# Optimization experiments

Hardware: AMD Instinct MI355X
Metric: run time of the kernel (lower is better)

Reference implementation:

```python
"""Hybrid streaming-encoder residual block (DEPTH layers) with two parallel linear-attention mixers.

Per layer:
  h = RMSNorm(x)
  one combined input projection of h -> Gated DeltaNet q/k/v/z/beta/a | GLA q/k/v/r/low-rank gate | two branch gates
  branch A: Gated DeltaNet (short causal conv + SiLU on q/k/v, L2-normed q/k, per-head decay, chunked delta rule)
  branch B: GLA (low-rank data-dependent per-key-channel decay, chunked)
  m = sigmoid(gA) * (oA @ P_A) + sigmoid(gB) * (oB @ P_B);  x = x + m @ W_out
  x = x + ConvGLU(RMSNorm(x))  (gate path passes a width-3 causal depthwise conv before SiLU)
Final RMSNorm.

Inputs: x (BATCH, SEQ, D_MODEL) float32 plus per-layer parameters stacked on a leading DEPTH axis.
Output: (BATCH, SEQ, D_MODEL).
"""
import math
import jax, jax.numpy as jnp
from jax import lax
import numpy as np

D_MODEL = 4096
BATCH = 4
SEQ = 2048
DEPTH = 1

CHUNK = 64
DN_HEADS = 16
DN_DK = 128
DN_DV = 128
DN_CONV = 4
DN_KEY = DN_HEADS * DN_DK
DN_VAL = DN_HEADS * DN_DV
DN_QKV = 2 * DN_KEY + DN_VAL
GLA_HEADS = 8
GLA_DK = 128
GLA_DV = 256
GLA_KEY = GLA_HEADS * GLA_DK
GLA_VAL = GLA_HEADS * GLA_DV
GLA_RANK = 16
GLA_TAU = 16
GLA_BLOCK = 16
D_FF = 11008
FFN_CONV = 3
EPS = 1e-6
IN_SIZES = (DN_QKV, DN_VAL, DN_HEADS, DN_HEADS, GLA_KEY, GLA_KEY, GLA_VAL, GLA_VAL, GLA_RANK, D_MODEL, D_MODEL)
IN_COLS = DN_QKV + DN_VAL + 2 * DN_HEADS + 2 * GLA_KEY + 2 * GLA_VAL + GLA_RANK + 2 * D_MODEL


def rms_norm(x, w):
    xf = x.astype(jnp.float32)
    y = xf * lax.rsqrt(jnp.mean(xf * xf, axis=-1, keepdims=True) + EPS)
    return (y * w.astype(jnp.float32)).astype(x.dtype)


def gated_rms_norm(o, w, z):
    of = o.astype(jnp.float32)
    y = of * lax.rsqrt(jnp.mean(of * of, axis=-1, keepdims=True) + EPS)
    return y * w.astype(jnp.float32) * jax.nn.silu(z.astype(jnp.float32))


def l2_norm(x):
    return x * lax.rsqrt(jnp.sum(x * x, axis=-1, keepdims=True) + EPS)


def causal_dwconv(x, w):
    K = w.shape[0]
    T = x.shape[1]
    xp = jnp.pad(x, ((0, 0), (K - 1, 0), (0, 0)))
    y = xp[:, 0:T, :] * w[0]
    for i in range(1, K):
        y = y + xp[:, i:i + T, :] * w[i]
    return y


def gated_deltanet_chunked(q, k, v, beta, g):
    Bsz, T, H, dk = q.shape
    dv = v.shape[-1]
    N = T // CHUNK

    def chunks(t):
        return t.reshape(Bsz, N, CHUNK, H, t.shape[-1]).transpose(1, 0, 3, 2, 4)

    q = chunks(q) * (DN_DK ** -0.5)
    k = chunks(k)
    v = chunks(v)
    beta = chunks(beta[..., None])[..., 0]
    g = chunks(g[..., None])[..., 0]
    b = jnp.cumsum(g, axis=-1)
    tril = jnp.tril(jnp.ones((CHUNK, CHUNK), bool))
    decay = jnp.exp(jnp.where(tril, b[..., :, None] - b[..., None, :], -jnp.inf))
    k_beta = k * beta[..., None]
    a = jnp.einsum('nbhid,nbhjd->nbhij', k_beta, k) * decay
    eye = jnp.broadcast_to(jnp.eye(CHUNK, dtype=jnp.float32), a.shape)
    t_inv = lax.linalg.triangular_solve(a, eye, left_side=True, lower=True, unit_diagonal=True)
    w = t_inv @ (k_beta * jnp.exp(b)[..., None])
    u = t_inv @ (v * beta[..., None])
    att = jnp.einsum('nbhid,nbhjd->nbhij', q, k) * decay

    def step(S, c):
        qc, kc, uc, wc, attc, bc = c
        v_new = uc - wc @ S
        o = (qc * jnp.exp(bc)[..., None]) @ S + attc @ v_new
        b_last = bc[..., -1:]
        S = jnp.exp(b_last)[..., None] * S + jnp.einsum('bhcd,bhce->bhde', kc * jnp.exp(b_last - bc)[..., None], v_new)
        return S, o

    S0 = jnp.zeros((Bsz, H, dk, dv), jnp.float32)
    _, o = lax.scan(step, S0, (q, k, u, w, att, b))
    return o.transpose(1, 0, 3, 2, 4).reshape(Bsz, T, H, dv)


def gla_chunked(q, k, v, gk):
    Bsz, T, H, dk = q.shape
    dv = v.shape[-1]
    N = T // GLA_BLOCK

    def blocks(t):
        return t.reshape(Bsz, N, GLA_BLOCK, H, t.shape[-1]).transpose(1, 0, 3, 2, 4)

    causal = jnp.tril(jnp.ones((GLA_BLOCK, GLA_BLOCK), bool))[:, :, None]

    def step(S, blk):
        qb, kb, vb, gb = blk
        b = jnp.cumsum(gb, axis=2)
        diff = jnp.where(causal, b[:, :, :, None, :] - b[:, :, None, :, :], -jnp.inf)
        att = jnp.sum(qb[:, :, :, None, :] * kb[:, :, None, :, :] * jnp.exp(diff), axis=-1)
        o = jnp.einsum('bhid,bhde->bhie', qb * jnp.exp(b), S) + jnp.einsum('bhij,bhje->bhie', att, vb)
        b_last = b[:, :, -1:, :]
        S = jnp.exp(b_last[:, :, 0, :, None]) * S + jnp.einsum('bhjd,bhje->bhde', kb * jnp.exp(b_last - b), vb)
        return S, o

    S0 = jnp.zeros((Bsz, H, dk, dv), jnp.float32)
    _, o = lax.scan(step, S0, (blocks(q * (GLA_DK ** -0.5)), blocks(k), blocks(v), blocks(gk)))
    return o.transpose(1, 0, 3, 2, 4).reshape(Bsz, T, H, dv)


def mixer_sublayer(x, norm_w, w_in, dn_conv_w, dn_a_log, dn_dt_bias, dn_norm_w,
                   gla_w_alpha2, gla_b_alpha, gla_norm_w, w_branch_dn, w_branch_gla, w_out):
    Bsz, T, _ = x.shape
    f32 = jnp.float32
    h = rms_norm(x, norm_w)
    proj = h @ w_in
    split_at = list(np.cumsum(IN_SIZES)[:-1])
    (dn_qkv, dn_z, dn_b, dn_a, gl_q, gl_k, gl_v, gl_r, gl_lr, gate_dn, gate_gla) = jnp.split(proj, split_at, axis=-1)

    qkv = jax.nn.silu(causal_dwconv(dn_qkv, dn_conv_w)).astype(f32)
    dq, dk, dv = jnp.split(qkv, [DN_KEY, 2 * DN_KEY], axis=-1)
    dq = l2_norm(dq.reshape(Bsz, T, DN_HEADS, DN_DK))
    dk = l2_norm(dk.reshape(Bsz, T, DN_HEADS, DN_DK))
    dv = dv.reshape(Bsz, T, DN_HEADS, DN_DV)
    beta = jax.nn.sigmoid(dn_b.astype(f32))
    g = -jnp.exp(dn_a_log.astype(f32)) * jax.nn.softplus(dn_a.astype(f32) + dn_dt_bias.astype(f32))
    o_dn = gated_deltanet_chunked(dq, dk, dv, beta, g)
    o_dn = gated_rms_norm(o_dn, dn_norm_w, dn_z.reshape(Bsz, T, DN_HEADS, DN_DV))
    o_dn = o_dn.reshape(Bsz, T, DN_VAL).astype(x.dtype)

    gq = gl_q.astype(f32).reshape(Bsz, T, GLA_HEADS, GLA_DK)
    gk_ = gl_k.astype(f32).reshape(Bsz, T, GLA_HEADS, GLA_DK)
    gv = gl_v.astype(f32).reshape(Bsz, T, GLA_HEADS, GLA_DV)
    log_alpha = jax.nn.log_sigmoid((gl_lr @ gla_w_alpha2 + gla_b_alpha).astype(f32)) / GLA_TAU
    log_alpha = log_alpha.reshape(Bsz, T, GLA_HEADS, GLA_DK)
    o_gla = gla_chunked(gq, gk_, gv, log_alpha)
    o_gla = gated_rms_norm(o_gla, gla_norm_w, gl_r.reshape(Bsz, T, GLA_HEADS, GLA_DV))
    o_gla = o_gla.reshape(Bsz, T, GLA_VAL).astype(x.dtype)

    merged = jax.nn.sigmoid(gate_dn) * (o_dn @ w_branch_dn) + jax.nn.sigmoid(gate_gla) * (o_gla @ w_branch_gla)
    return x + merged @ w_out


def ffn_sublayer(x, norm_w, w_ffn_in, ffn_conv_w, ffn_conv_b, w_ffn_out):
    h = rms_norm(x, norm_w)
    gate, up = jnp.split(h @ w_ffn_in, 2, axis=-1)
    gate = causal_dwconv(gate, ffn_conv_w) + ffn_conv_b
    return x + (jax.nn.silu(gate) * up) @ w_ffn_out


def setup_inputs(seed: int = 0) -> dict:
    key = jax.random.key(seed)
    ks = jax.random.split(key, 20)
    f32 = jnp.float32
    L = DEPTH

    def nrm(k, shape, scale):
        return jax.random.normal(k, shape, f32) * scale

    x = jax.random.normal(ks[0], (BATCH, SEQ, D_MODEL), f32)
    norm_mix_w = 1.0 + nrm(ks[1], (L, D_MODEL), 0.01)
    w_in = nrm(ks[2], (L, D_MODEL, IN_COLS), D_MODEL ** -0.5)
    dn_conv_w = nrm(ks[3], (L, DN_CONV, DN_QKV), DN_CONV ** -0.5)
    dn_a_log = jnp.log(jax.random.uniform(ks[4], (L, DN_HEADS), f32, 1.0, 16.0))
    dt = jnp.exp(jax.random.uniform(ks[5], (L, DN_HEADS), f32, math.log(1e-3), math.log(1e-1)))
    dn_dt_bias = dt + jnp.log(-jnp.expm1(-dt))
    dn_norm_w = 1.0 + nrm(ks[6], (L, DN_DV), 0.01)
    gla_w_alpha2 = nrm(ks[7], (L, GLA_RANK, GLA_KEY), GLA_RANK ** -0.5)
    gla_b_alpha = nrm(ks[8], (L, GLA_KEY), 0.01)
    gla_norm_w = 1.0 + nrm(ks[9], (L, GLA_DV), 0.01)
    w_branch_dn = nrm(ks[10], (L, DN_VAL, D_MODEL), DN_VAL ** -0.5)
    w_branch_gla = nrm(ks[11], (L, GLA_VAL, D_MODEL), GLA_VAL ** -0.5)
    w_out = nrm(ks[12], (L, D_MODEL, D_MODEL), D_MODEL ** -0.5)
    norm_ffn_w = 1.0 + nrm(ks[13], (L, D_MODEL), 0.01)
    w_ffn_in = nrm(ks[14], (L, D_MODEL, 2 * D_FF), D_MODEL ** -0.5)
    ffn_conv_w = nrm(ks[15], (L, FFN_CONV, D_FF), FFN_CONV ** -0.5)
    ffn_conv_b = nrm(ks[16], (L, D_FF), 0.01)
    w_ffn_out = nrm(ks[17], (L, D_FF, D_MODEL), D_FF ** -0.5)
    norm_final_w = 1.0 + nrm(ks[18], (D_MODEL,), 0.01)
    return {'x': x, 'norm_mix_w': norm_mix_w, 'w_in': w_in, 'dn_conv_w': dn_conv_w,
            'dn_a_log': dn_a_log, 'dn_dt_bias': dn_dt_bias, 'dn_norm_w': dn_norm_w,
            'gla_w_alpha2': gla_w_alpha2, 'gla_b_alpha': gla_b_alpha, 'gla_norm_w': gla_norm_w,
            'w_branch_dn': w_branch_dn, 'w_branch_gla': w_branch_gla, 'w_out': w_out,
            'norm_ffn_w': norm_ffn_w, 'w_ffn_in': w_ffn_in, 'ffn_conv_w': ffn_conv_w,
            'ffn_conv_b': ffn_conv_b, 'w_ffn_out': w_ffn_out, 'norm_final_w': norm_final_w}


def reference(x, norm_mix_w, w_in, dn_conv_w, dn_a_log, dn_dt_bias, dn_norm_w,
              gla_w_alpha2, gla_b_alpha, gla_norm_w, w_branch_dn, w_branch_gla, w_out,
              norm_ffn_w, w_ffn_in, ffn_conv_w, ffn_conv_b, w_ffn_out, norm_final_w):
    for l in range(DEPTH):
        x = mixer_sublayer(x, norm_mix_w[l], w_in[l], dn_conv_w[l], dn_a_log[l], dn_dt_bias[l], dn_norm_w[l],
                           gla_w_alpha2[l], gla_b_alpha[l], gla_norm_w[l], w_branch_dn[l], w_branch_gla[l], w_out[l])
        x = ffn_sublayer(x, norm_ffn_w[l], w_ffn_in[l], ffn_conv_w[l], ffn_conv_b[l], w_ffn_out[l])
    return rms_norm(x, norm_final_w)
```

## Files before the change

### kernel.hip

```cpp
#define MK_ONE_LAUNCH 1
#include <hip/hip_runtime.h>
#include <cstdio>
#include <cstdint>
namespace pg8 {
#define PG8_LAS __attribute__((address_space(3)))
typedef unsigned short bf16_t;
typedef short bf16x8 __attribute__((ext_vector_type(8)));
typedef float f32x4 __attribute__((ext_vector_type(4)));
typedef unsigned u32x4 __attribute__((ext_vector_type(4)));
constexpr int BM = 256, BK = 64, HALF = 128, HTB = HALF * BK * 2  , STAGE_BYTES = 8 * HTB, NXCD = 8, WGM = 8;

__host__ __device__ __forceinline__ int lds_byte(int r, int c) { const int st = (r >> 4) * 2 + (c >> 5), rr = r & 15, cc = c & 31, ob = rr * 64 + cc * 2; return st * 1024 + (ob ^ (((ob >> 9) & 1) << 5)); }
__host__ __device__ __forceinline__ void stage_rc(int b, int& R, int& C) { const int st = b / 1024, sb = b % 1024, swz = sb ^ (((sb >> 9) & 1) << 5); R = (st >> 1) * 16 + swz / 64; C = (st & 1) * 32 + (swz % 64) / 2; }
__host__ __device__ __forceinline__ int perm32(int rho) { const int n = rho >> 4, i = rho & 15; return 8 * (i >> 2) + 4 * n + (i & 3); }

struct Unit { int pm, pn; };
struct Gemm { const bf16_t* A; const bf16_t* Bt; int M, N, K; };

struct StaticOrder {
    int nM, nN, nwg, G, c;
    __host__ __device__ void init(int M, int N, int G_, int c_) { nM = M / BM; nN = N / BM; nwg = nM * nN; G = G_; c = c_; }
    __host__ __device__ bool next(int i, Unit& u) const {
        const long L = (long)i * G + c; if (L >= nwg) return false;
        int wgid = (int)L; { const int q = nwg / NXCD, r = nwg % NXCD, xcd = wgid % NXCD, off = wgid / NXCD; wgid = (xcd < r ? xcd * (q + 1) : r * (q + 1) + (xcd - r) * q) + off; }
        const int nig = WGM * nN, gid = wgid / nig, fm = gid * WGM, gsz = (nM - fm) < WGM ? (nM - fm) : WGM;
        u.pm = fm + ((wgid % nig) % gsz); u.pn = (wgid % nig) / gsz; return true;
    }
    __device__ __forceinline__ void a_ready(const Unit&) const {}
    __device__ __forceinline__ void done(const Unit&) const {}
};

__device__ __forceinline__ unsigned cvt_pk_bf16(float lo, float hi) { unsigned r; asm volatile("v_cvt_pk_bf16_f32 %0, %1, %2" : "=v"(r) : "v"(lo), "v"(hi)); return r; }
__device__ __forceinline__ float bf_lo(unsigned w) { return __uint_as_float(w << 16); }
__device__ __forceinline__ float bf_hi(unsigned w) { return __uint_as_float(w & 0xffff0000u); }
__device__ __forceinline__ float sigm(float x) { return __builtin_amdgcn_rcpf(1.0f + __expf(-x)); }
template <int N> __device__ __forceinline__ float dpp_shr(float old, float x) { return __int_as_float(__builtin_amdgcn_update_dpp(__float_as_int(old), __float_as_int(x), 0x110 + N, 0xf, 0xf, false)); }
template <int N> __device__ __forceinline__ float dpp_shl(float x) { return __int_as_float(__builtin_amdgcn_update_dpp(0, __float_as_int(x), 0x100 + N, 0xf, 0xf, true)); }
#define PG8_DPP_SHR(old, x, n) dpp_shr<n>((old), (x))
#define PG8_DPP_SHL(x, n) dpp_shl<n>((x))
enum { EPI_BF16 = 0, EPI_BRA = 1, EPI_BRB = 2, EPI_RES = 3 };
template <int MODE> struct Epi {
    static constexpr bool PERM = true, AFTER_DRAIN = false;
    bf16_t* Ob; int ldo; float* Of; int ldf; const float* R; int ldr; const bf16_t* Gt; int ldg;
    __device__ __forceinline__ void operator()(const f32x4 (&acc)[2][2][4][2], const Unit& u, int wr, int wc, int fr, int fq) const {
        const int row0 = u.pm * BM + wr * 64 + fr, col0 = u.pn * BM + wc * 32 + 8 * fq;
#pragma unroll
        for (int ai = 0; ai < 2; ++ai)
#pragma unroll
            for (int m = 0; m < 4; ++m) { const size_t row = (size_t)(row0 + ai * HALF + m * 16);
#pragma unroll
                for (int bj = 0; bj < 2; ++bj) { const int col = col0 + bj * HALF; f32x4 v0 = acc[ai][bj][m][0], v1 = acc[ai][bj][m][1];
                    if (MODE == EPI_BRA || MODE == EPI_BRB) { const u32x4 g = *(const u32x4*)(Gt + row * ldg + col);
                        v0[0] *= sigm(bf_lo(g.x)); v0[1] *= sigm(bf_hi(g.x)); v0[2] *= sigm(bf_lo(g.y)); v0[3] *= sigm(bf_hi(g.y));
                        v1[0] *= sigm(bf_lo(g.z)); v1[1] *= sigm(bf_hi(g.z)); v1[2] *= sigm(bf_lo(g.w)); v1[3] *= sigm(bf_hi(g.w)); }
                    if (MODE == EPI_BRB) { const float* t = Of + row * ldf + col; v0 += *(const f32x4*)t; v1 += *(const f32x4*)(t + 4); }
                    if (MODE == EPI_RES) { const float* t = R + row * ldr + col; v0 += *(const f32x4*)t; v1 += *(const f32x4*)(t + 4); }
                    if (MODE == EPI_BF16 || MODE == EPI_BRB) { u32x4 w; w.x = cvt_pk_bf16(v0[0], v0[1]); w.y = cvt_pk_bf16(v0[2], v0[3]); w.z = cvt_pk_bf16(v1[0], v1[1]); w.w = cvt_pk_bf16(v1[2], v1[3]);
                        *(u32x4*)(Ob + row * ldo + col) = w; }
                    else { float* o = Of + row * ldf + col; *(f32x4*)o = v0; *(f32x4*)(o + 4) = v1; } }
                asm volatile("" ::: "memory"); }
    }
};

struct EpiRes2 {
    static constexpr bool PERM = true, AFTER_DRAIN = false;
    float* X1; bf16_t* Xb; const float* R; int ld; unsigned long long* ssq;
    __device__ __forceinline__ void operator()(const f32x4 (&acc)[2][2][4][2], const Unit& u, int wr, int wc, int fr, int fq) const {
        const int row0 = u.pm * BM + wr * 64 + fr, col0 = u.pn * BM + wc * 32 + 8 * fq;
#pragma unroll
        for (int ai = 0; ai < 2; ++ai)
#pragma unroll
            for (int m = 0; m < 4; ++m) { const size_t row = (size_t)(row0 + ai * HALF + m * 16); float ss = 0.f;
#pragma unroll
                for (int bj = 0; bj < 2; ++bj) { const int col = col0 + bj * HALF; const float* t = R + row * ld + col;
                    const f32x4 v0 = acc[ai][bj][m][0] + *(const f32x4*)t, v1 = acc[ai][bj][m][1] + *(const f32x4*)(t + 4);
                    float* o = X1 + row * ld + col; *(f32x4*)o = v0; *(f32x4*)(o + 4) = v1;
                    u32x4 w; w.x = cvt_pk_bf16(v0[0], v0[1]); w.y = cvt_pk_bf16(v0[2], v0[3]); w.z = cvt_pk_bf16(v1[0], v1[1]); w.w = cvt_pk_bf16(v1[2], v1[3]);
                    *(u32x4*)(Xb + row * ld + col) = w;
                    ss += (v0[0] * v0[0] + v0[1] * v0[1]) + (v0[2] * v0[2] + v0[3] * v0[3]) + (v1[0] * v1[0] + v1[1] * v1[1]) + (v1[2] * v1[2] + v1[3] * v1[3]); }
                ss += __shfl_xor(ss, 16); ss += __shfl_xor(ss, 32);
                if (fq == 0) atomicAdd(ssq + row, (unsigned long long)(ss * 16777216.0f + 0.5f));
                asm volatile("" ::: "memory"); }
    }
};

struct EpiGlu {
    static constexpr bool PERM = true, AFTER_DRAIN = false;
    bf16_t* HID; int ldh; const float* cw; const float* cb; int nch; float* GTAIL; float* GHEAD; float* UHEAD; PG8_LAS float* xl; const unsigned long long* ssq;
    __device__ __forceinline__ void operator()(f32x4 (&acc)[2][2][4][2], const Unit& u, int wr, int wc, int fr, int fq) const {
        const int ch0 = u.pn * 128 + wc * 32 + 8 * fq;
#pragma unroll
        for (int ai = 0; ai < 2; ++ai)
#pragma unroll
            for (int m = 0; m < 4; ++m) { const float rs = 1.0f / sqrtf((float)ssq[u.pm * BM + ai * HALF + wr * 64 + m * 16 + fr] * (1.0f / (16777216.0f * 4096.0f)) + 1e-6f);
#pragma unroll
                for (int bj = 0; bj < 2; ++bj) { acc[ai][bj][m][0] *= rs; acc[ai][bj][m][1] *= rs; } }
        if (fr >= 14) {
#pragma unroll
            for (int ai = 0; ai < 2; ++ai) { PG8_LAS float* d = xl + ((wr * 4 + wc) * 2 + ai) * 64 + (fr - 14) * 32 + 8 * fq; *(PG8_LAS f32x4*)d = acc[ai][0][3][0]; *(PG8_LAS f32x4*)(d + 4) = acc[ai][0][3][1]; }
        }
        asm volatile("s_waitcnt lgkmcnt(0)" ::: "memory"); __builtin_amdgcn_s_barrier(); asm volatile("" ::: "memory");
        f32x4 w[3][2], bb[2];
#pragma unroll
        for (int k = 0; k < 3; ++k) { w[k][0] = *(const f32x4*)(cw + (size_t)k * nch + ch0); w[k][1] = *(const f32x4*)(cw + (size_t)k * nch + ch0 + 4); }
        bb[0] = *(const f32x4*)(cb + ch0); bb[1] = *(const f32x4*)(cb + ch0 + 4);
#pragma unroll
        for (int ai = 0; ai < 2; ++ai) {
            f32x4 p1[2], p2[2];
            { f32x4 t0 = (f32x4){0.f, 0.f, 0.f, 0.f}, t1 = t0;
              if (!(ai == 0 && wr == 0)) { const int pwr = wr ^ 1, pai = (wr == 1) ? ai : ai - 1; const PG8_LAS float* sp = xl + ((pwr * 4 + wc) * 2 + pai) * 64 + (fr & 1) * 32 + 8 * fq; t0 = *(const PG8_LAS f32x4*)sp; t1 = *(const PG8_LAS f32x4*)(sp + 4); }
#pragma unroll
              for (int j = 0; j < 4; ++j) { p1[0][j] = PG8_DPP_SHL(t0[j], 15); p1[1][j] = PG8_DPP_SHL(t1[j], 15); p2[0][j] = PG8_DPP_SHL(t0[j], 14); p2[1][j] = PG8_DPP_SHL(t1[j], 14); } }
#pragma unroll
            for (int m = 0; m < 4; ++m) {
                const size_t row = (size_t)(u.pm * BM + ai * HALF + wr * 64 + m * 16 + fr);
                f32x4 hv[2];
#pragma unroll
                for (int n = 0; n < 2; ++n)
#pragma unroll
                    for (int j = 0; j < 4; ++j) { const float g = acc[ai][0][m][n][j];
                        const float g1 = PG8_DPP_SHR(p1[n][j], g, 1), g2 = PG8_DPP_SHR(p2[n][j], g, 2);
                        p1[n][j] = PG8_DPP_SHL(g, 15); p2[n][j] = PG8_DPP_SHL(g, 14);
                        const float y = bb[n][j] + w[0][n][j] * g2 + w[1][n][j] * g1 + w[2][n][j] * g;
                        hv[n][j] = y * __builtin_amdgcn_rcpf(1.0f + __expf(-y)) * acc[ai][1][m][n][j]; }
                u32x4 o; o.x = cvt_pk_bf16(hv[0][0], hv[0][1]); o.y = cvt_pk_bf16(hv[0][2], hv[0][3]); o.z = cvt_pk_bf16(hv[1][0], hv[1][1]); o.w = cvt_pk_bf16(hv[1][2], hv[1][3]);
                *(u32x4*)(HID + row * ldh + ch0) = o;
            }
        }
        if (wr == 0 && fr < 2) { float* g = GHEAD + ((size_t)u.pm * 2 + fr) * nch + ch0; float* q = UHEAD + ((size_t)u.pm * 2 + fr) * nch + ch0;
            *(f32x4*)g = acc[0][0][0][0]; *(f32x4*)(g + 4) = acc[0][0][0][1]; *(f32x4*)q = acc[0][1][0][0]; *(f32x4*)(q + 4) = acc[0][1][0][1]; }
        if (wr == 1 && fr >= 14) { float* g = GTAIL + ((size_t)u.pm * 2 + (fr - 14)) * nch + ch0; *(f32x4*)g = acc[1][0][3][0]; *(f32x4*)(g + 4) = acc[1][0][3][1]; }
    }
};

template <class Epi, class Sched, bool ALIGN_EPI = false, bool SP2 = false>
__device__ __forceinline__ void gemm_phase(PG8_LAS unsigned char* lds, const Gemm g, const Sched& S, const Epi& E) {
    const int tid = threadIdx.x, wid = __builtin_amdgcn_readfirstlane(tid >> 6), lane = tid & 63, wr = wid >> 2, wc = wid & 3, fr = lane & 15, fq = lane >> 4;
    const int K = g.K, nt = K / BK;
    unsigned voffA[2], voffB[2];
#pragma unroll
    for (int i = 0; i < 2; ++i) { int R, C; stage_rc(tid * 16 + i * 8192, R, C); const int Rb = Epi::PERM ? ((R & ~31) + perm32(R & 31)) : R;
        voffA[i] = (unsigned)(R * K + C) * 2u; voffB[i] = (unsigned)(Rb * K + C) * 2u; }
    const size_t kstep = (size_t)(BK * 2);
    const size_t hstep = (size_t)HALF * K * 2;
    const size_t tstep = 2 * hstep;
    const unsigned ldsw = (unsigned)wid * 1024u;
    const int aoff = lds_byte(wr * 64 + fr, fq * 8), boff = lds_byte(wc * 32 + fr, fq * 8);
#define PG8_SA(b, h) (((b) * 2 + (h)) * HTB)
#define PG8_SB(b, h) ((4 + (b) * 2 + (h)) * HTB)
#define PG8_STAGE(bufoff, gbase, voff) do { _Pragma("unroll") for (int _i = 0; _i < 2; ++_i) \
        __builtin_amdgcn_global_load_lds((const unsigned*)((const char*)(gbase) + (voff)[_i]), (PG8_LAS unsigned*)(lds + (bufoff) + ldsw + _i * 8192), 16, 0, 0); } while (0)
#define PG8_LDA(dst, b, h) do { _Pragma("unroll") for (int m = 0; m < 4; ++m) _Pragma("unroll") for (int k = 0; k < 2; ++k) dst[m][k] = *(const PG8_LAS bf16x8*)(lds + PG8_SA(b, h) + aoff + m * 2048 + k * 1024); } while (0)
#define PG8_LDB(dst, b, h) do { _Pragma("unroll") for (int n = 0; n < 2; ++n) _Pragma("unroll") for (int k = 0; k < 2; ++k) dst[n][k] = *(const PG8_LAS bf16x8*)(lds + PG8_SB(b, h) + boff + n * 2048 + k * 1024); } while (0)
#define PG8_MMA(ai, bj, At, Bt) do { __builtin_amdgcn_s_setprio(1); _Pragma("unroll") for (int m = 0; m < 4; ++m) _Pragma("unroll") for (int n = 0; n < 2; ++n) _Pragma("unroll") for (int k = 0; k < 2; ++k) \
        acc[ai][bj][m][n] = __builtin_amdgcn_mfma_f32_16x16x32_bf16(Bt[n][k], At[m][k], acc[ai][bj][m][n], 0, 0, 0); __builtin_amdgcn_s_setprio(0); } while (0)
#define PG8_WAIT_V(n) asm volatile("s_waitcnt vmcnt(" #n ")" ::: "memory")
#define PG8_WAIT_L(n) asm volatile("s_waitcnt lgkmcnt(" #n ")" ::: "memory")
#define PG8_BAR __builtin_amdgcn_s_barrier()
#define PG8_SCHED __builtin_amdgcn_sched_barrier(0)
    Unit cur, nxt; int ui = 0;
    if (!S.next(0, cur)) return;
    f32x4 acc[2][2][4][2];
#pragma unroll
    for (int a = 0; a < 2; ++a)
#pragma unroll
        for (int b = 0; b < 2; ++b)
#pragma unroll
            for (int m = 0; m < 4; ++m)
#pragma unroll
                for (int n = 0; n < 2; ++n) acc[a][b][m][n] = (f32x4){0.f, 0.f, 0.f, 0.f};
    bf16x8 At[4][2], B0[2][2], B1[2][2];
    const char* cA = (const char*)g.A + (size_t)cur.pm * tstep; const char* cB = (const char*)g.Bt + (size_t)cur.pn * tstep;
    S.a_ready(cur);
    if constexpr (SP2) {
        PG8_STAGE(PG8_SB(0, 0), cB, voffB); PG8_STAGE(PG8_SB(0, 1), cB + hstep, voffB); PG8_STAGE(PG8_SA(0, 0), cA, voffA); PG8_STAGE(PG8_SA(0, 1), cA + hstep, voffA);
        if (wr == 1) PG8_BAR;
        PG8_WAIT_V(2); PG8_BAR;
        PG8_STAGE(PG8_SB(1, 0), cB + kstep, voffB); PG8_STAGE(PG8_SA(1, 0), cA + kstep, voffA); PG8_STAGE(PG8_SB(1, 1), cB + hstep + kstep, voffB);
        PG8_WAIT_V(6); PG8_BAR;
    } else {
        PG8_STAGE(PG8_SB(0, 0), cB, voffB); PG8_STAGE(PG8_SA(0, 0), cA, voffA); PG8_STAGE(PG8_SB(0, 1), cB + hstep, voffB); PG8_STAGE(PG8_SA(0, 1), cA + hstep, voffA);
        if (wr == 1) PG8_BAR;
        PG8_WAIT_V(4); PG8_BAR;
        PG8_STAGE(PG8_SB(1, 0), cB + kstep, voffB); PG8_STAGE(PG8_SA(1, 0), cA + kstep, voffA); PG8_STAGE(PG8_SB(1, 1), cB + hstep + kstep, voffB);
        PG8_WAIT_V(6); PG8_BAR;
    }
    for (;;) {
        const bool has_next = S.next(ui + 1, nxt);
        const char* nA = has_next ? (const char*)g.A + (size_t)nxt.pm * tstep : cA; const char* nB = has_next ? (const char*)g.Bt + (size_t)nxt.pn * tstep : cB;
        for (int t = 0; t < nt; t += 2) {
            const bool last = (t == nt - 2);
            const char* a1 = cA + (size_t)(t + 1) * kstep;
            const char* a2 = last ? nA : cA + (size_t)(t + 2) * kstep; const char* b2 = last ? nB : cB + (size_t)(t + 2) * kstep;
            const char* a3 = a2 + kstep; const char* b3 = b2 + kstep;
            if (last && has_next) S.a_ready(nxt);
            if constexpr (SP2) {
            PG8_LDB(B0, 0, 0); PG8_LDB(B1, 0, 1); PG8_SCHED; PG8_LDA(At, 0, 0); PG8_STAGE(PG8_SA(1, 1), a1 + hstep, voffA);
            PG8_WAIT_V(8); PG8_WAIT_L(0); PG8_BAR; PG8_MMA(0, 0, At, B0); PG8_MMA(0, 1, At, B1); PG8_BAR; PG8_SCHED;
            PG8_LDA(At, 0, 1); PG8_STAGE(PG8_SB(0, 0), b2, voffB); PG8_STAGE(PG8_SB(0, 1), b2 + hstep, voffB); PG8_STAGE(PG8_SA(0, 0), a2, voffA);
            PG8_WAIT_V(8); PG8_WAIT_L(0); PG8_BAR; PG8_MMA(1, 0, At, B0); PG8_MMA(1, 1, At, B1); PG8_BAR; PG8_SCHED;
            PG8_LDB(B0, 1, 0); PG8_LDB(B1, 1, 1); PG8_SCHED; PG8_LDA(At, 1, 0); PG8_STAGE(PG8_SA(0, 1), a2 + hstep, voffA);
            PG8_WAIT_V(8); PG8_WAIT_L(0); PG8_BAR; PG8_MMA(0, 0, At, B0); PG8_MMA(0, 1, At, B1); PG8_BAR; PG8_SCHED;
            PG8_LDA(At, 1, 1); PG8_STAGE(PG8_SB(1, 0), b3, voffB); PG8_STAGE(PG8_SB(1, 1), b3 + hstep, voffB); PG8_STAGE(PG8_SA(1, 0), a3, voffA);
            PG8_WAIT_V(8); PG8_WAIT_L(0); PG8_BAR; PG8_MMA(1, 0, At, B0); PG8_MMA(1, 1, At, B1); PG8_BAR; PG8_SCHED;
            } else {
            PG8_LDB(B0, 0, 0); PG8_SCHED; PG8_LDA(At, 0, 0); PG8_STAGE(PG8_SA(1, 1), a1 + hstep, voffA);
            PG8_WAIT_L(8); PG8_BAR; PG8_WAIT_L(0); PG8_MMA(0, 0, At, B0); PG8_BAR; PG8_SCHED;
            PG8_LDB(B1, 0, 1); PG8_STAGE(PG8_SB(0, 0), b2, voffB);
            PG8_BAR; PG8_WAIT_L(0); PG8_MMA(0, 1, At, B1); PG8_BAR;
            PG8_LDA(At, 0, 1); PG8_STAGE(PG8_SA(0, 0), a2, voffA);
            PG8_BAR; PG8_WAIT_L(0); PG8_MMA(1, 0, At, B0); PG8_BAR; PG8_SCHED;
            PG8_STAGE(PG8_SB(0, 1), b2 + hstep, voffB);
            PG8_WAIT_V(6); PG8_BAR; PG8_MMA(1, 1, At, B1); PG8_BAR;
            PG8_LDB(B0, 1, 0); PG8_SCHED; PG8_LDA(At, 1, 0); PG8_STAGE(PG8_SA(0, 1), a2 + hstep, voffA);
            PG8_WAIT_L(8); PG8_BAR; PG8_WAIT_L(0); PG8_MMA(0, 0, At, B0); PG8_BAR; PG8_SCHED;
            PG8_LDB(B1, 1, 1); PG8_STAGE(PG8_SB(1, 0), b3, voffB);
            PG8_BAR; PG8_WAIT_L(0); PG8_MMA(0, 1, At, B1); PG8_BAR;
            PG8_LDA(At, 1, 1); PG8_STAGE(PG8_SA(1, 0), a3, voffA);
            PG8_BAR; PG8_WAIT_L(0); PG8_MMA(1, 0, At, B0); PG8_BAR; PG8_SCHED;
            PG8_STAGE(PG8_SB(1, 1), b3 + hstep, voffB);
            PG8_WAIT_V(6); PG8_BAR; PG8_MMA(1, 1, At, B1); PG8_BAR;
            }
        }
        if constexpr (ALIGN_EPI) { if (wr == 0) PG8_BAR; }
        if constexpr (!Epi::AFTER_DRAIN) { E(acc, cur, wr, wc, fr, fq); S.done(cur); }
        if (!has_next) break;
#pragma unroll
        for (int a = 0; a < 2; ++a)
#pragma unroll
            for (int b = 0; b < 2; ++b)
#pragma unroll
                for (int m = 0; m < 4; ++m)
#pragma unroll
                    for (int n = 0; n < 2; ++n) acc[a][b][m][n] = (f32x4){0.f, 0.f, 0.f, 0.f};
        cur = nxt; cA = nA; cB = nB; ++ui;
        if constexpr (ALIGN_EPI) { if (wr == 1) PG8_BAR; }
    }
    PG8_WAIT_V(0);
    if constexpr (!ALIGN_EPI) { if (wr == 0) PG8_BAR; }
    PG8_BAR;
    if constexpr (Epi::AFTER_DRAIN) { E.fused(acc, cur, wr, wc, fr, fq, lds, wid, lane); S.done(cur); }
#undef PG8_SA
#undef PG8_SB
#undef PG8_STAGE
#undef PG8_LDA
#undef PG8_LDB
#undef PG8_MMA
#undef PG8_WAIT_V
#undef PG8_WAIT_L
#undef PG8_BAR
#undef PG8_SCHED
}
}

constexpr int NWAVES = 8;
constexpr int BATCH = 4, SEQ = 2048, D = 4096, M = BATCH * SEQ;
constexpr int DN_H = 16, DN_DK = 128, DN_DV = 128, DN_KEY = 2048, DN_VAL = 2048, DN_QKV = 6144;
constexpr int GL_H = 8, GL_DK = 128, GL_DV = 256, GL_KEY = 1024, GL_VAL = 2048, GL_RANK = 16;
constexpr int DFF = 11008, IN_COLS = 22576;
constexpr float EPS = 1e-6f;
constexpr int PN = 22528;
constexpr int PC_QKV = 0, PC_Z = 6144, PC_GQ = 8192, PC_GK = 9216, PC_GV = 10240, PC_GR = 12288, PC_GATE_DN = 14336, PC_GATE_GLA = 18432;
constexpr int PSM = 64;
constexpr int NGU = 2 * DFF;

constexpr size_t MiB = 1u << 20;
constexpr size_t WS_CTL = 0, CTL_ZERO_BYTES = 1 * MiB;
constexpr size_t WS_WIN = 1 * MiB, WS_WSM = 177 * MiB, WS_WBDN = 178 * MiB, WS_WBGLA = 194 * MiB, WS_WOUT = 210 * MiB, WS_WFIN = 242 * MiB, WS_WFOUT = 414 * MiB;
constexpr size_t WS_H = 500 * MiB, WS_PROJ = 564 * MiB, WS_PSMALL = 916 * MiB;
constexpr size_t WS_DW = 918 * MiB, WS_DQE = 950 * MiB, WS_DKT = 982 * MiB, WS_DAT = 1014 * MiB, WS_DU = 1030 * MiB, WS_DDL = 1094 * MiB;
constexpr size_t WS_GQE = 1096 * MiB, WS_GKT = 1112 * MiB, WS_GAT = 1128 * MiB, WS_GVT = 1136 * MiB, WS_GDL = 1168 * MiB;
constexpr size_t WS_EK = 1170 * MiB;
constexpr size_t WS_QF = 918 * MiB, WS_KF = 982 * MiB, WS_VF = 1046 * MiB, WS_BETA = 1094 * MiB, WS_G = WS_BETA + 512 * 1024;
constexpr size_t WS_ODN = 1208 * MiB, WS_OGLA = 1272 * MiB, WS_ONDN = 1336 * MiB, WS_ONGLA = 1368 * MiB, WS_END = 1400 * MiB;
constexpr size_t WS_TMP = 918 * MiB, WS_MERGED = 1046 * MiB, WS_X1 = 1110 * MiB, WS_GU = WS_PROJ, WS_HID = WS_WIN;
static_assert(WS_WIN + (size_t)PN * D * 2 <= WS_WSM && WS_WFIN + (size_t)NGU * D * 2 <= WS_WFOUT && WS_WFOUT + (size_t)D * DFF * 2 <= WS_H, "ws map (weights)");
static_assert(WS_PROJ + (size_t)M * PN * 2 <= WS_PSMALL && WS_GU + (size_t)M * NGU * 2 <= WS_PSMALL && WS_HID + (size_t)M * DFF * 2 <= WS_WSM, "ws map (activations)");
static_assert(WS_X1 + (size_t)M * D * 4 <= WS_ONDN, "ws map (x1)");
constexpr size_t WS_GTAIL = WS_MERGED, WS_GHEAD = WS_MERGED + 4 * MiB, WS_UHEAD = WS_MERGED + 8 * MiB;
constexpr size_t WS_SSQ = WS_CTL + 256 * 1024;
constexpr int CW_BAR = 4096;

constexpr int RING_OFF = 0, RING_BYTES = 131072;
constexpr int LDSCTL_OFF = RING_BYTES, MISC_OFF = LDSCTL_OFF + 320;
constexpr int PTR_OFF = LDSCTL_OFF + 512;
constexpr int XL_OFF = LDSCTL_OFF + 1024;
constexpr int LDS_BYTES = 147456;

#define GAS __attribute__((address_space(1)))
#define LAS __attribute__((address_space(3)))
typedef unsigned short bf16;
typedef unsigned v4u __attribute__((ext_vector_type(4)));
typedef unsigned v2u __attribute__((ext_vector_type(2)));
typedef float f32x4 __attribute__((ext_vector_type(4)));
typedef float f32x2 __attribute__((ext_vector_type(2)));
typedef short bf16x8 __attribute__((ext_vector_type(8)));
typedef GAS unsigned gu32;
#define RLX_AGENT __ATOMIC_RELAXED, __HIP_MEMORY_SCOPE_AGENT
#define LDS_WAIT() asm volatile("s_waitcnt lgkmcnt(0)" ::: "memory")
#define VM_WAIT() asm volatile("s_waitcnt vmcnt(0)" ::: "memory")
__device__ __forceinline__ unsigned f2bf(float f) { unsigned u = __builtin_bit_cast(unsigned, f); return (u + 0x7fffu + ((u >> 16) & 1u)) >> 16; }
__device__ __forceinline__ unsigned pk2(float lo, float hi) { return f2bf(lo) | (f2bf(hi) << 16); }
__device__ __forceinline__ float bflo(unsigned w) { return __uint_as_float(w << 16); }
__device__ __forceinline__ float bfhi(unsigned w) { return __uint_as_float(w & 0xffff0000u); }
__device__ __forceinline__ float bf1(bf16 b) { return __uint_as_float((unsigned)b << 16); }
__device__ __forceinline__ float sigmoid_f(float x) { return 1.0f / (1.0f + expf(-x)); }
__device__ __forceinline__ float silu_f(float x) { return x / (1.0f + expf(-x)); }
__device__ __forceinline__ float softplus_f(float x) { return fmaxf(x, 0.f) + log1pf(expf(-fabsf(x))); }
__device__ __forceinline__ float logsigmoid_f(float x) { return fminf(x, 0.f) - log1pf(expf(-fabsf(x))); }
__device__ __forceinline__ float wave_sum(float v) {
#pragma unroll
    for (int o = 1; o < 64; o <<= 1) v += __shfl_xor(v, o);
    return v;
}

#define XB_TMO      128
#define XB_XCNT(j)  (256  + 64 * (j))
#define XB_XSUB(j)  (1280 + 64 * (j))
#define XB_XGEN(j)  (2304 + 64 * (j))
#define XB_TOP      3328
#define XB_TOPGEN   3392
#define XCD_BAR_WORDS 3456
#define XB_SPIN_CAP (1u << 18)

__device__ __forceinline__ unsigned xb_ld(unsigned* p)              { return __hip_atomic_load(p, __ATOMIC_RELAXED, __HIP_MEMORY_SCOPE_AGENT); }
__device__ __forceinline__ unsigned xb_add(unsigned* p, unsigned v) { return __hip_atomic_fetch_add(p, v, __ATOMIC_RELAXED, __HIP_MEMORY_SCOPE_AGENT); }
__device__ __forceinline__ unsigned xb_xcc_id() { return (unsigned)__builtin_amdgcn_s_getreg((3 << 11) | 20) & 0xFu; }
#define XB_SPIN(cond, bar) do { unsigned _sp = 0; while (cond) { __builtin_amdgcn_s_sleep(1); \
    if ((++_sp & 255u) == 0u) { if (xb_ld(&(bar)[XB_TMO])) break; if (_sp > XB_SPIN_CAP) { atomicAdd(&(bar)[XB_TMO], 1u); break; } } } } while (0)

struct XcdBarrier {
    unsigned* bar; unsigned x;
    volatile LAS unsigned* st;
};

__device__ __forceinline__ XcdBarrier xcd_barrier_post(unsigned* bar, volatile LAS unsigned* st) {
    XcdBarrier b; b.bar = bar; b.x = xb_xcc_id(); b.st = st;
    if (threadIdx.x == 0) (void)xb_add(&bar[XB_XCNT(b.x)], 1u);
    return b;
}
__device__ __forceinline__ void xcd_barrier_complete(unsigned* bar, unsigned x, unsigned& nloc, unsigned& nx) {
    const unsigned G = gridDim.x * gridDim.y * gridDim.z;
    unsigned sum, cnt, mine, sp = 0u;
    for (;;) {
        sum = 0u; cnt = 0u; mine = 0u;
#pragma unroll
        for (unsigned j = 0; j < 16; ++j) { const unsigned c = xb_ld(&bar[XB_XCNT(j)]); sum += c; cnt += (c > 0u) ? 1u : 0u; mine = (j == x) ? c : mine; }
        if (sum == G) break;
        __builtin_amdgcn_s_sleep(1);
        if ((++sp & 255u) == 0u) { if (xb_ld(&bar[XB_TMO])) break; if (sp > XB_SPIN_CAP) { atomicAdd(&bar[XB_TMO], 1u); break; } }
    }
    nloc = mine > 0u ? mine : 1u; nx = cnt > 0u ? cnt : 1u;
}

__device__ __forceinline__ void xcd_barrier(const XcdBarrier& b) {
    asm volatile("s_waitcnt vmcnt(0)" ::: "memory");
    __syncthreads();
    if (threadIdx.x == 0) {
        unsigned* bar = b.bar;
        __builtin_amdgcn_s_waitcnt(0);
        unsigned nloc = b.st[0], nx = b.st[1];
        if (nloc == 0u) { xcd_barrier_complete(bar, b.x, nloc, nx); b.st[0] = nloc; b.st[1] = nx; }
        const unsigned old = xb_add(&bar[XB_XSUB(b.x)], 1u);
        const unsigned gen = old / nloc;
        if (old + 1u == (gen + 1u) * nloc) {
            __builtin_amdgcn_fence(__ATOMIC_RELEASE, "agent");
            asm volatile("s_waitcnt vmcnt(0)" ::: "memory");
            const unsigned og = xb_add(&bar[XB_TOP], 1u);
            const unsigned tg = og / nx;
            if (og + 1u == (tg + 1u) * nx) xb_add(&bar[XB_TOPGEN], 1u);
            else XB_SPIN(xb_ld(&bar[XB_TOPGEN]) == tg, bar);
            __builtin_amdgcn_fence(__ATOMIC_ACQUIRE, "agent");
            xb_add(&bar[XB_XGEN(b.x)], 1u);
            asm volatile("s_waitcnt vmcnt(0)" ::: "memory");
        } else {
            XB_SPIN(xb_ld(&bar[XB_XGEN(b.x)]) == gen, bar);
            __builtin_amdgcn_fence(__ATOMIC_ACQUIRE, "agent");
            asm volatile("s_waitcnt vmcnt(0)" ::: "memory");
        }
    }
    __syncthreads();
}

struct Frame {
    LAS unsigned char* lds;
    volatile LAS unsigned* MISC;
    gu32* ctl;
    int tid, lane, wave;
    int vcu, G;
    unsigned char* ws;
    const float* in[19];
    float* out;
};
enum { I_X = 0, I_NORM_MIX, I_W_IN, I_DN_CONV, I_DN_ALOG, I_DN_DTB, I_DN_NORM, I_GL_WA2, I_GL_BA, I_GL_NORM, I_W_BDN, I_W_BGLA, I_W_OUT, I_NORM_FFN, I_W_FIN, I_FFN_CW, I_FFN_CB, I_W_FOUT, I_NORM_FIN };

__device__ __forceinline__ unsigned long long lds_ptr_get(Frame& F, int i) {
    const volatile LAS unsigned* p = (const volatile LAS unsigned*)(F.lds + PTR_OFF) + 2 * i;
    const unsigned lo = __builtin_amdgcn_readfirstlane(p[0]), hi = __builtin_amdgcn_readfirstlane(p[1]);
    return ((unsigned long long)hi << 32) | lo;
}
__device__ __forceinline__ void frame_reload(Frame& F) {
#pragma unroll
    for (int i = 0; i < 19; ++i) F.in[i] = (const float*)lds_ptr_get(F, i);
    F.out = (float*)lds_ptr_get(F, 19); F.ws = (unsigned char*)lds_ptr_get(F, 20); F.ctl = (gu32*)(F.ws + WS_CTL);
}

__device__ __forceinline__ void transpose_item(const float* W, size_t ldw, int k0, int sn0, bf16* WT, size_t ldk, int dn0, LAS float* scr, int lane, const float* ksc) {
    const int nq = lane & 7, kr = lane >> 3;
    f32x4 v[8];
#pragma unroll
    for (int i = 0; i < 8; ++i) v[i] = *(const GAS f32x4*)(W + (size_t)(k0 + 8 * i + kr) * ldw + sn0 + 4 * nq);
    if (ksc) {
#pragma unroll
        for (int i = 0; i < 8; ++i) v[i] *= ksc[k0 + 8 * i + kr]; }
#pragma unroll
    for (int i = 0; i < 8; ++i) { LAS float* d = scr + (8 * i + kr) * 33 + 4 * nq; d[0] = v[i].x; d[1] = v[i].y; d[2] = v[i].z; d[3] = v[i].w; }
    LDS_WAIT(); asm volatile("" ::: "memory");
    const int c = lane >> 3;
#pragma unroll
    for (int j = 0; j < 4; ++j) { const int n = (lane & 7) + 8 * j; const LAS float* s = scr + (8 * c) * 33 + n;
        v4u o; o.x = pk2(s[0 * 33], s[1 * 33]); o.y = pk2(s[2 * 33], s[3 * 33]); o.z = pk2(s[4 * 33], s[5 * 33]); o.w = pk2(s[6 * 33], s[7 * 33]);
        *(GAS v4u*)(WT + (size_t)(dn0 + n) * ldk + k0 + 8 * c) = o; }
    LDS_WAIT(); asm volatile("" ::: "memory");
}
__device__ __forceinline__ void rms_row(const float* xrow, const float* w, bf16* obf, float* of32, int lane) {
    const GAS f32x4* xr = (const GAS f32x4*)xrow + lane;
    f32x4 v[16]; float s = 0.f;
#pragma unroll
    for (int j = 0; j < 16; ++j) { v[j] = xr[64 * j]; s += (v[j].x * v[j].x + v[j].y * v[j].y) + (v[j].z * v[j].z + v[j].w * v[j].w); }
    const float rstd = 1.0f / sqrtf(wave_sum(s) * (1.f / D) + EPS);
    const GAS f32x4* wr = (const GAS f32x4*)w + lane;
    if (obf) { GAS v2u* o8 = (GAS v2u*)obf + lane;
#pragma unroll
        for (int j = 0; j < 16; ++j) { const f32x4 g = wr[64 * j]; v2u o; o.x = pk2(v[j].x * rstd * g.x, v[j].y * rstd * g.y); o.y = pk2(v[j].z * rstd * g.z, v[j].w * rstd * g.w); o8[64 * j] = o; } }
    else { GAS f32x4* o = (GAS f32x4*)of32 + lane;
#pragma unroll
        for (int j = 0; j < 16; ++j) { const f32x4 g = wr[64 * j]; o[64 * j] = (f32x4){v[j].x * rstd * g.x, v[j].y * rstd * g.y, v[j].z * rstd * g.z, v[j].w * rstd * g.w}; } }
}

__device__ __forceinline__ void p0_prologue(Frame& F) {
    LAS float* scr = (LAS float*)(F.lds + RING_OFF + F.wave * 16384);
    const int gw = F.vcu * NWAVES + F.wave, NGW = F.G * NWAVES;
    bf16* WIN = (bf16*)(F.ws + WS_WIN); bf16* WSM = (bf16*)(F.ws + WS_WSM); bf16* WBDN = (bf16*)(F.ws + WS_WBDN); bf16* WBGLA = (bf16*)(F.ws + WS_WBGLA);
    bf16* WOUT = (bf16*)(F.ws + WS_WOUT); bf16* WFIN = (bf16*)(F.ws + WS_WFIN); bf16* WFOUT = (bf16*)(F.ws + WS_WFOUT);
    constexpr int NB_IN = PN / 32, I_IN = (D / 64) * NB_IN;
    constexpr int I_SM = (D / 64) * 2;
    constexpr int I_BR = (2048 / 64) * (D / 32);
    constexpr int I_OUT = (D / 64) * (D / 32);
    constexpr int NB_FI = NGU / 32, I_FI = (D / 64) * NB_FI;
    constexpr int I_FO = (DFF / 64) * (D / 32);
    constexpr int NITEMS = I_IN + I_SM + 2 * I_BR + I_OUT + I_FI + I_FO;
    for (int it = gw; it < NITEMS; it += NGW) {
        int r = it;
        if (r < I_IN) { const int kb = r / NB_IN, nb = r % NB_IN, n0 = 32 * nb; const int sn0 = n0 + (n0 >= PC_GATE_DN ? 48 : (n0 >= PC_GQ ? 32 : 0));
            transpose_item(F.in[I_W_IN], IN_COLS, 64 * kb, sn0, WIN, D, n0, scr, F.lane, nullptr); continue; } r -= I_IN;
        if (r < I_SM) { const int kb = r >> 1, nb = r & 1; transpose_item(F.in[I_W_IN], IN_COLS, 64 * kb, nb ? 14368 : 8192, WSM, D, 32 * nb, scr, F.lane, nullptr); continue; } r -= I_SM;
        if (r < I_BR) { const int kb = r / (D / 32), nb = r % (D / 32); transpose_item(F.in[I_W_BDN], D, 64 * kb, 32 * nb, WBDN, 2048, 32 * nb, scr, F.lane, nullptr); continue; } r -= I_BR;
        if (r < I_BR) { const int kb = r / (D / 32), nb = r % (D / 32); transpose_item(F.in[I_W_BGLA], D, 64 * kb, 32 * nb, WBGLA, 2048, 32 * nb, scr, F.lane, nullptr); continue; } r -= I_BR;
        if (r < I_OUT) { const int kb = r / (D / 32), nb = r % (D / 32); transpose_item(F.in[I_W_OUT], D, 64 * kb, 32 * nb, WOUT, D, 32 * nb, scr, F.lane, nullptr); continue; } r -= I_OUT;
        if (r < I_FI) { const int kb = r / NB_FI, nb = r % NB_FI, n0 = 32 * nb, j = n0 >> 8, i = n0 & 255; const int sn0 = (i < 128) ? (128 * j + i) : (DFF + 128 * j + (i - 128));
            transpose_item(F.in[I_W_FIN], NGU, 64 * kb, sn0, WFIN, D, n0, scr, F.lane, F.in[I_NORM_FFN]); continue; } r -= I_FI;
        { const int kb = r / (D / 32), nb = r % (D / 32); transpose_item(F.in[I_W_FOUT], D, 64 * kb, 32 * nb, WFOUT, DFF, 32 * nb, scr, F.lane, nullptr); }
    }
    bf16* H = (bf16*)(F.ws + WS_H);
    for (int m = gw; m < M; m += NGW) rms_row(F.in[I_X] + (size_t)m * D, F.in[I_NORM_MIX], H + (size_t)m * D, nullptr, F.lane);
}

__device__ __forceinline__ void p1_skinny(Frame& F) {
    const bf16* H = (const bf16*)(F.ws + WS_H); const bf16* WSM = (const bf16*)(F.ws + WS_WSM); float* PS = (float*)(F.ws + WS_PSMALL);
    const int lane = F.lane, fr = lane & 15, fq = lane >> 4;
    for (int t = (int)blockIdx.x + F.G * F.wave; t < M / 16; t += F.G * NWAVES) {
        const int row0 = 16 * t;
        const bf16* ap = H + (size_t)(row0 + fr) * D + 8 * fq; const bf16* bp = WSM + (size_t)fr * D + 8 * fq;
        f32x4 acc[4] = {{0.f, 0.f, 0.f, 0.f}, {0.f, 0.f, 0.f, 0.f}, {0.f, 0.f, 0.f, 0.f}, {0.f, 0.f, 0.f, 0.f}};
#pragma unroll 4
        for (int kk = 0; kk < D / 32; ++kk) {
            const bf16x8 a = *(const GAS bf16x8*)(ap + kk * 32);
#pragma unroll
            for (int cb = 0; cb < 4; ++cb) { const bf16x8 b = *(const GAS bf16x8*)(bp + (size_t)cb * 16 * D + kk * 32); acc[cb] = __builtin_amdgcn_mfma_f32_16x16x32_bf16(a, b, acc[cb], 0, 0, 0); }
        }
#pragma unroll
        for (int cb = 0; cb < 4; ++cb)
#pragma unroll
            for (int r = 0; r < 4; ++r) PS[(size_t)(row0 + 4 * fq + r) * PSM + cb * 16 + fr] = acc[cb][r];
    }
}


constexpr int PQ = 136, PT = 72;
constexpr float QSCALE = 0.08838834764831845f;
__device__ __forceinline__ float silu_fast(float x) { return x / (1.0f + __expf(-x)); }
__device__ __forceinline__ v4u pack8(const float* y) { v4u o; o.x = pk2(y[0], y[1]); o.y = pk2(y[2], y[3]); o.z = pk2(y[4], y[5]); o.w = pk2(y[6], y[7]); return o; }
#define MFMA16(a, b, c) __builtin_amdgcn_mfma_f32_16x16x32_bf16((a), (b), (c), 0, 0, 0)

__device__ __forceinline__ void dn_conv16(const bf16* P, const float* cw, int tg, int t, int col, float (&y)[16]) {
#pragma unroll
    for (int c = 0; c < 16; ++c) y[c] = 0.f;
    v4u x0[4], x1[4];
#pragma unroll
    for (int i = 0; i < 4; ++i) {
        const bf16* src = P + (size_t)((t - 3 + i >= 0) ? tg - 3 + i : tg) * PN + PC_QKV + col;
        x0[i] = *(const GAS v4u*)src; x1[i] = *(const GAS v4u*)(src + 8);
    }
#pragma unroll
    for (int i = 0; i < 4; ++i) {
        const float m = (t - 3 + i >= 0) ? 1.f : 0.f;
        const float* w = cw + (size_t)i * DN_QKV + col;
        const f32x4 w0 = *(const GAS f32x4*)w * m, w1 = *(const GAS f32x4*)(w + 4) * m, w2 = *(const GAS f32x4*)(w + 8) * m, w3 = *(const GAS f32x4*)(w + 12) * m;
        y[0] += w0.x * bflo(x0[i].x); y[1] += w0.y * bfhi(x0[i].x); y[2] += w0.z * bflo(x0[i].y); y[3] += w0.w * bfhi(x0[i].y);
        y[4] += w1.x * bflo(x0[i].z); y[5] += w1.y * bfhi(x0[i].z); y[6] += w1.z * bflo(x0[i].w); y[7] += w1.w * bfhi(x0[i].w);
        y[8] += w2.x * bflo(x1[i].x); y[9] += w2.y * bfhi(x1[i].x); y[10] += w2.z * bflo(x1[i].y); y[11] += w2.w * bfhi(x1[i].y);
        y[12] += w3.x * bflo(x1[i].z); y[13] += w3.y * bfhi(x1[i].z); y[14] += w3.z * bflo(x1[i].w); y[15] += w3.w * bfhi(x1[i].w);
        asm volatile("" ::: "memory");
    }
#pragma unroll
    for (int c = 0; c < 16; ++c) y[c] = silu_fast(y[c]);
}

constexpr int LP_KN = 0, LP_QN = 17408, LP_KB = 34816, LP_KDT = 52224, LP_RHS = 0, LP_A = 70656, LP_BV = 87040, LP_BETA = 87296;
__device__ __forceinline__ void dn_prep_chunk(Frame& F, int ch) {
    int tid = F.tid; asm volatile("" : "+v"(tid));
    const int lane = tid & 63, wave = F.wave, fr = lane & 15, fq = lane >> 4;
    const int h = ch & 15, bn = ch >> 4, n = bn & 31, b = bn >> 5, tg0 = b * SEQ + n * 64;
    const size_t id = (size_t)((b * DN_H + h) * 32 + n);
    LAS unsigned char* L = F.lds + RING_OFF;
    LAS bf16* Kn = (LAS bf16*)(L + LP_KN); LAS bf16* Qn = (LAS bf16*)(L + LP_QN); LAS bf16* KB = (LAS bf16*)(L + LP_KB); LAS bf16* KDTl = (LAS bf16*)(L + LP_KDT);
    LAS float* RHS = (LAS float*)(L + LP_RHS); LAS float* Al = (LAS float*)(L + LP_A);
    const bf16* PROJ = (const bf16*)(F.ws + WS_PROJ); const float* PS = (const float*)(F.ws + WS_PSMALL);
    bf16* DW = (bf16*)(F.ws + WS_DW) + id * 8192; bf16* DQE = (bf16*)(F.ws + WS_DQE) + id * 8192; bf16* DKT = (bf16*)(F.ws + WS_DKT) + id * 8192;
    bf16* DAT = (bf16*)(F.ws + WS_DAT) + id * 4096; float* DU = (float*)(F.ws + WS_DU) + id * 8192; float* DDL = (float*)(F.ws + WS_DDL);
    float gp, betal;
    { const int tgl = tg0 + lane;
      gp = -expf(F.in[I_DN_ALOG][h]) * softplus_f(PS[(size_t)tgl * PSM + 16 + h] + F.in[I_DN_DTB][h]);
#pragma unroll
      for (int o = 1; o < 64; o <<= 1) { const float tt = __shfl_up(gp, o); if (lane >= o) gp += tt; }
      betal = sigmoid_f(PS[(size_t)tgl * PSM + h]); }
    const int row = tid >> 3, cg = tid & 7, t = n * 64 + row, tg = tg0 + row, c0 = 16 * cg;
    const float bt = __shfl(gp, row), bl = __shfl(gp, 63), beta = __shfl(betal, row), eb = __expf(bt), ekd = __expf(bl - bt);
    float k[16], v[16];
    {
        float q[16], tmp[16];
        dn_conv16(PROJ, F.in[I_DN_CONV], tg, t, h * 128 + c0, q);
        float sq = 0.f;
#pragma unroll
        for (int c = 0; c < 16; ++c) sq += q[c] * q[c];
        sq += __shfl_xor(sq, 1); sq += __shfl_xor(sq, 2); sq += __shfl_xor(sq, 4);
        const float iq = QSCALE * __builtin_amdgcn_rsqf(sq + EPS);
#pragma unroll
        for (int c = 0; c < 16; ++c) { q[c] *= iq; tmp[c] = q[c] * eb; }
        *(LAS v4u*)(Qn + row * PQ + c0) = pack8(q); *(LAS v4u*)(Qn + row * PQ + c0 + 8) = pack8(q + 8);
        *(GAS v4u*)(DQE + row * 128 + c0) = pack8(tmp); *(GAS v4u*)(DQE + row * 128 + c0 + 8) = pack8(tmp + 8);
        asm volatile("" ::: "memory");
    }
    {
        float tmp[16];
        dn_conv16(PROJ, F.in[I_DN_CONV], tg, t, 2048 + h * 128 + c0, k);
        float sk = 0.f;
#pragma unroll
        for (int c = 0; c < 16; ++c) sk += k[c] * k[c];
        sk += __shfl_xor(sk, 1); sk += __shfl_xor(sk, 2); sk += __shfl_xor(sk, 4);
        const float ik = __builtin_amdgcn_rsqf(sk + EPS);
#pragma unroll
        for (int c = 0; c < 16; ++c) { k[c] *= ik; tmp[c] = k[c] * beta; }
        *(LAS v4u*)(Kn + row * PQ + c0) = pack8(k); *(LAS v4u*)(Kn + row * PQ + c0 + 8) = pack8(k + 8);
        *(LAS v4u*)(KB + row * PQ + c0) = pack8(tmp); *(LAS v4u*)(KB + row * PQ + c0 + 8) = pack8(tmp + 8);
#pragma unroll
        for (int c = 0; c < 16; ++c) KDTl[(c0 + c) * PT + row] = (bf16)f2bf(k[c] * ekd);
        asm volatile("" ::: "memory");
    }
    dn_conv16(PROJ, F.in[I_DN_CONV], tg, t, 4096 + h * 128 + c0, v);
    if (tid == 0) DDL[id] = __expf(bl);
    __syncthreads();
    {
        const int rb = wave >> 1;
        f32x4 kk[2] = {{0.f, 0.f, 0.f, 0.f}, {0.f, 0.f, 0.f, 0.f}}, qk[2] = {{0.f, 0.f, 0.f, 0.f}, {0.f, 0.f, 0.f, 0.f}};
#pragma unroll
        for (int ks = 0; ks < 4; ++ks) {
            const bf16x8 a = *(const LAS bf16x8*)(Kn + (16 * rb + fr) * PQ + 32 * ks + 8 * fq);
#pragma unroll
            for (int c2 = 0; c2 < 2; ++c2) { const int cb = (wave & 1) * 2 + c2;
                const bf16x8 b1 = *(const LAS bf16x8*)(KB + (16 * cb + fr) * PQ + 32 * ks + 8 * fq);
                const bf16x8 b2 = *(const LAS bf16x8*)(Qn + (16 * cb + fr) * PQ + 32 * ks + 8 * fq);
                kk[c2] = MFMA16(a, b1, kk[c2]); qk[c2] = MFMA16(a, b2, qk[c2]); }
        }
#pragma unroll
        for (int c2 = 0; c2 < 2; ++c2) { const int cb = (wave & 1) * 2 + c2, i = 16 * cb + fr, j0 = 16 * rb + 4 * fq; const float bi = __shfl(gp, i);
            f32x4 av; float at[4];
#pragma unroll
            for (int r = 0; r < 4; ++r) { const int j = j0 + r; const float bj = __shfl(gp, j); const float dec = (i >= j) ? __expf(bi - bj) : 0.f; av[r] = (i > j) ? kk[c2][r] * dec : 0.f; at[r] = (i >= j) ? qk[c2][r] * dec : 0.f; }
            *(LAS f32x4*)(Al + i * 64 + j0) = av;
            v2u w; w.x = pk2(at[0], at[1]); w.y = pk2(at[2], at[3]); *(GAS v2u*)(DAT + i * 64 + j0) = w; }
#pragma unroll
        for (int i = 0; i < 2; ++i) { const int id2 = tid + 512 * i, r = id2 >> 3, c = id2 & 7; *(GAS v4u*)(DKT + r * 64 + 8 * c) = *(const LAS v4u*)(KDTl + r * PT + 8 * c); }
    }
    __syncthreads();
    {
#pragma unroll
        for (int c = 0; c < 16; c += 4) {
            *(LAS f32x4*)(RHS + row * 256 + c0 + c) = (f32x4){k[c] * beta * eb, k[c + 1] * beta * eb, k[c + 2] * beta * eb, k[c + 3] * beta * eb};
            *(LAS f32x4*)(RHS + row * 256 + 128 + c0 + c) = (f32x4){v[c] * beta, v[c + 1] * beta, v[c + 2] * beta, v[c + 3] * beta}; }
    }
    __syncthreads();
    if (wave < 4) {
        const int c = 64 * wave + lane;
        unsigned abase = LP_A; asm volatile("" : "+v"(abase));
        const LAS float* Av = (const LAS float*)(L + abase);
        float X[64];
#pragma unroll
        for (int i = 0; i < 64; ++i) {
            float x0 = RHS[i * 256 + c], x1 = 0.f, x2 = 0.f, x3 = 0.f;
#pragma unroll
            for (int j4 = 0; j4 < i; j4 += 4) {
                const f32x4 a = *(const LAS f32x4*)(Av + i * 64 + j4);
                x0 -= a.x * X[j4];
                if (j4 + 1 < i) x1 -= a.y * X[j4 + 1];
                if (j4 + 2 < i) x2 -= a.z * X[j4 + 2];
                if (j4 + 3 < i) x3 -= a.w * X[j4 + 3];
            }
            X[i] = (x0 + x1) + (x2 + x3);
            asm volatile("" ::: "memory");
        }
        if (wave < 2) { bf16* pw = DW + c;
#pragma unroll
            for (int i = 0; i < 64; ++i) { *pw = (bf16)f2bf(-X[i]); pw += 128; asm volatile("" : "+v"(pw)); }
        } else { float* pu = DU + (c - 128);
#pragma unroll
            for (int i = 0; i < 64; ++i) { *pu = X[i]; pu += 128; asm volatile("" : "+v"(pu)); }
        }
    }
    __syncthreads();
}

constexpr int LG_QE = 0, LG_KE = 17408, LG_VT = 34816, LG_LR = 71680, LG_TOT = 75776;
__device__ __forceinline__ void gla_prep_chunk(Frame& F, int ch) {
    int tid = F.tid; asm volatile("" : "+v"(tid));
    const int lane = tid & 63, wave = F.wave, fr = lane & 15, fq = lane >> 4;
    const int h = ch & 7, bn = ch >> 3, n = bn & 31, b = bn >> 5, tg0 = b * SEQ + n * 64;
    const size_t id = (size_t)((b * GL_H + h) * 32 + n);
    LAS unsigned char* L = F.lds + RING_OFF;
    LAS bf16* QEl = (LAS bf16*)(L + LG_QE); LAS bf16* KEl = (LAS bf16*)(L + LG_KE); LAS bf16* VTl = (LAS bf16*)(L + LG_VT);
    LAS float* lrl = (LAS float*)(L + LG_LR); LAS float* tot = (LAS float*)(L + LG_TOT);
    const bf16* PROJ = (const bf16*)(F.ws + WS_PROJ); const float* PS = (const float*)(F.ws + WS_PSMALL);
    bf16* GQE = (bf16*)(F.ws + WS_GQE) + id * 8192; bf16* GKT = (bf16*)(F.ws + WS_GKT) + id * 8192; bf16* GAT = (bf16*)(F.ws + WS_GAT) + id * 4096;
    bf16* GVT = (bf16*)(F.ws + WS_GVT) + id * 16384; float* GDL = (float*)(F.ws + WS_GDL) + id * 128;
#pragma unroll
    for (int i = 0; i < 2; ++i) { const int e = tid + 512 * i; lrl[e] = PS[(size_t)(tg0 + (e >> 4)) * PSM + 32 + (e & 15)]; }
#pragma unroll
    for (int i = 0; i < 4; ++i) { const int e = tid + 512 * i, r = e >> 5, c = e & 31; const v4u x = *(const GAS v4u*)(PROJ + (size_t)(tg0 + r) * PN + PC_GV + h * 256 + 8 * c);
        LAS bf16* d = VTl + (8 * c) * PT + r;
        d[0 * PT] = (bf16)(x.x & 0xffffu); d[1 * PT] = (bf16)(x.x >> 16); d[2 * PT] = (bf16)(x.y & 0xffffu); d[3 * PT] = (bf16)(x.y >> 16);
        d[4 * PT] = (bf16)(x.z & 0xffffu); d[5 * PT] = (bf16)(x.z >> 16); d[6 * PT] = (bf16)(x.w & 0xffffu); d[7 * PT] = (bf16)(x.w >> 16); }
    const int d = tid & 127, rg = tid >> 7, r0 = 16 * rg, col = h * 128 + d;
    float w2[16];
#pragma unroll
    for (int r = 0; r < 16; ++r) w2[r] = F.in[I_GL_WA2][(size_t)r * GL_KEY + col];
    const float ba = F.in[I_GL_BA][col];
    float qv[16], kv[16];
#pragma unroll
    for (int i = 0; i < 16; ++i) { const size_t o = (size_t)(tg0 + r0 + i) * PN + h * 128 + d; qv[i] = bf1(PROJ[o + PC_GQ]) * QSCALE; kv[i] = bf1(PROJ[o + PC_GK]); }
    __syncthreads();
    float cs[16]; float run = 0.f;
#pragma unroll
    for (int i = 0; i < 16; ++i) { float x = ba;
#pragma unroll
        for (int r = 0; r < 16; r += 4) { const f32x4 l4 = *(const LAS f32x4*)(lrl + (r0 + i) * 16 + r); x += l4.x * w2[r] + l4.y * w2[r + 1] + l4.z * w2[r + 2] + l4.w * w2[r + 3]; }
        run += (fminf(x, 0.f) - __logf(1.0f + __expf(-fabsf(x)))) * (1.f / 16.f); cs[i] = run; }
    tot[rg * 128 + d] = run;
    __syncthreads();
    float off = 0.f, bl = 0.f;
#pragma unroll
    for (int g = 0; g < 4; ++g) { const float tg_ = tot[g * 128 + d]; if (g < rg) off += tg_; bl += tg_; }
    {
        float kd[16];
#pragma unroll
        for (int i = 0; i < 16; ++i) { const float bb = off + cs[i]; QEl[(r0 + i) * PQ + d] = (bf16)f2bf(qv[i] * __expf(bb)); KEl[(r0 + i) * PQ + d] = (bf16)f2bf(kv[i] * __expf(-bb)); kd[i] = kv[i] * __expf(bl - bb); }
        *(GAS v4u*)(GKT + d * 64 + r0) = pack8(kd); *(GAS v4u*)(GKT + d * 64 + r0 + 8) = pack8(kd + 8);
        if (rg == 0) GDL[d] = expf(bl);
    }
    __syncthreads();
    {
        const int rb = wave >> 1;
        f32x4 qk[2] = {{0.f, 0.f, 0.f, 0.f}, {0.f, 0.f, 0.f, 0.f}};
#pragma unroll
        for (int ks = 0; ks < 4; ++ks) {
            const bf16x8 a = *(const LAS bf16x8*)(KEl + (16 * rb + fr) * PQ + 32 * ks + 8 * fq);
#pragma unroll
            for (int c2 = 0; c2 < 2; ++c2) { const int cb = (wave & 1) * 2 + c2; const bf16x8 b2 = *(const LAS bf16x8*)(QEl + (16 * cb + fr) * PQ + 32 * ks + 8 * fq); qk[c2] = MFMA16(a, b2, qk[c2]); }
        }
#pragma unroll
        for (int c2 = 0; c2 < 2; ++c2) { const int cb = (wave & 1) * 2 + c2, i = 16 * cb + fr, j0 = 16 * rb + 4 * fq; float at[4];
#pragma unroll
            for (int r = 0; r < 4; ++r) at[r] = (i >= j0 + r) ? qk[c2][r] : 0.f;
            v2u w; w.x = pk2(at[0], at[1]); w.y = pk2(at[2], at[3]); *(GAS v2u*)(GAT + i * 64 + j0) = w; }
#pragma unroll
        for (int i = 0; i < 2; ++i) { const int e = tid + 512 * i, r = e >> 4, c = e & 15; *(GAS v4u*)(GQE + r * 128 + 8 * c) = *(const LAS v4u*)(QEl + r * PQ + 8 * c); }
#pragma unroll
        for (int i = 0; i < 4; ++i) { const int e = tid + 512 * i, r = e >> 3, c = e & 7; *(GAS v4u*)(GVT + r * 64 + 8 * c) = *(const LAS v4u*)(VTl + r * PT + 8 * c); }
    }
    __syncthreads();
}

constexpr int LS_W = 0, LS_QE = 17408, LS_KDT = 34816, LS_ATT = 53248, LS_VN = 62464, LS_ST0 = 71680, LS_ST1 = 89088, LS_END = 106496;
template <bool DN> __device__ __forceinline__ void scan_task(Frame& F, int bh, int part) {
    constexpr int H = DN ? DN_H : GL_H, DV = DN ? DN_DV : GL_DV;
    const int tid = F.tid, lane = F.lane, wave = F.wave, fr = lane & 15, fq = lane >> 4;
    const int b = bh / H, h = bh % H, dv0 = 64 * part;
    LAS unsigned char* L = F.lds + RING_OFF;
    LAS bf16* Wl = (LAS bf16*)(L + LS_W); LAS bf16* QEl = (LAS bf16*)(L + LS_QE); LAS bf16* KDTl = (LAS bf16*)(L + LS_KDT); LAS bf16* ATTl = (LAS bf16*)(L + LS_ATT);
    LAS bf16* VNt = (LAS bf16*)(L + LS_VN);
    const bf16* gW = (const bf16*)(F.ws + WS_DW) + (size_t)bh * 32 * 8192;
    const bf16* gQE = (const bf16*)(F.ws + (DN ? WS_DQE : WS_GQE)) + (size_t)bh * 32 * 8192;
    const bf16* gKT = (const bf16*)(F.ws + (DN ? WS_DKT : WS_GKT)) + (size_t)bh * 32 * 8192;
    const bf16* gAT = (const bf16*)(F.ws + (DN ? WS_DAT : WS_GAT)) + (size_t)bh * 32 * 4096;
    const float* gU = (const float*)(F.ws + WS_DU) + (size_t)bh * 32 * 8192;
    const bf16* gVT = (const bf16*)(F.ws + WS_GVT) + (size_t)bh * 32 * 16384 + (size_t)dv0 * 64;
    const float* gDL = DN ? (const float*)(F.ws + WS_DDL) + (size_t)bh * 32 : (const float*)(F.ws + WS_GDL) + (size_t)bh * 32 * 128;
    float* gO = (float*)(F.ws + (DN ? WS_ODN : WS_OGLA)) + (size_t)(b * SEQ) * 2048 + h * DV + dv0;
    for (int e = tid; e < 17408 / 4; e += NWAVES * 64) ((LAS unsigned*)(L + LS_ST0))[e] = 0u;
    f32x4 Sacc[4] = {{0.f, 0.f, 0.f, 0.f}, {0.f, 0.f, 0.f, 0.f}, {0.f, 0.f, 0.f, 0.f}, {0.f, 0.f, 0.f, 0.f}};
    const int rw0 = tid >> 4, cw0 = tid & 15;
    const int rk0 = tid >> 3, ck0 = tid & 7;
    const int rb = wave >> 1, cbw = (wave & 1) * 2;
    v4u sW[2], sQ[2], sK[2], sA, sV; f32x4 sDL; float sdl = 0.f; float uN[2][4];
    sW[0] = sW[1] = sQ[0] = sQ[1] = sK[0] = sK[1] = sA = sV = (v4u){0u, 0u, 0u, 0u}; sDL = (f32x4){0.f, 0.f, 0.f, 0.f};
#define SCAN_LOAD(n_) do { const size_t o8 = (size_t)(n_) * 8192, o4 = (size_t)(n_) * 4096; \
        if (DN) { sW[0] = *(const GAS v4u*)(gW + o8 + tid * 8); sW[1] = *(const GAS v4u*)(gW + o8 + 4096 + tid * 8); } \
        sQ[0] = *(const GAS v4u*)(gQE + o8 + tid * 8); sQ[1] = *(const GAS v4u*)(gQE + o8 + 4096 + tid * 8); \
        sK[0] = *(const GAS v4u*)(gKT + o8 + tid * 8); sK[1] = *(const GAS v4u*)(gKT + o8 + 4096 + tid * 8); \
        sA = *(const GAS v4u*)(gAT + o4 + tid * 8); \
        if (DN) { sdl = gDL[(n_)]; _Pragma("unroll") for (int c2 = 0; c2 < 2; ++c2) _Pragma("unroll") for (int r = 0; r < 4; ++r) uN[c2][r] = gU[o8 + (16 * rb + 4 * fq + r) * 128 + dv0 + 16 * (cbw + c2) + fr]; } \
        else { sV = *(const GAS v4u*)(gVT + (size_t)(n_) * 16384 + tid * 8); sDL = *(const GAS f32x4*)(gDL + (n_) * 128 + 16 * wave + 4 * fq); } } while (0)
#define SCAN_STORE() do { \
        if (DN) { *(LAS v4u*)(Wl + rw0 * PQ + 8 * cw0) = sW[0]; *(LAS v4u*)(Wl + (rw0 + 32) * PQ + 8 * cw0) = sW[1]; } \
        *(LAS v4u*)(QEl + rw0 * PQ + 8 * cw0) = sQ[0]; *(LAS v4u*)(QEl + (rw0 + 32) * PQ + 8 * cw0) = sQ[1]; \
        *(LAS v4u*)(KDTl + rk0 * PT + 8 * ck0) = sK[0]; *(LAS v4u*)(KDTl + (rk0 + 64) * PT + 8 * ck0) = sK[1]; \
        *(LAS v4u*)(ATTl + rk0 * PT + 8 * ck0) = sA; \
        if (!DN) *(LAS v4u*)(VNt + rk0 * PT + 8 * ck0) = sV; } while (0)
    SCAN_LOAD(0);
    SCAN_STORE();
    float uC[2][4]; float dlC = sdl; f32x4 dlV = sDL;
#pragma unroll
    for (int c2 = 0; c2 < 2; ++c2)
#pragma unroll
        for (int r = 0; r < 4; ++r) uC[c2][r] = DN ? uN[c2][r] : 0.f;
    __syncthreads();
    for (int n = 0; n < 32; ++n) {
        LAS bf16* Sc = (LAS bf16*)(L + ((n & 1) ? LS_ST1 : LS_ST0)); LAS bf16* Sn = (LAS bf16*)(L + ((n & 1) ? LS_ST0 : LS_ST1));
        if (n + 1 < 32) SCAN_LOAD(n + 1);
        if (DN) {
            f32x4 va[2];
#pragma unroll
            for (int c2 = 0; c2 < 2; ++c2) va[c2] = (f32x4){uC[c2][0], uC[c2][1], uC[c2][2], uC[c2][3]};
#pragma unroll
            for (int ks = 0; ks < 4; ++ks) { const bf16x8 a = *(const LAS bf16x8*)(Wl + (16 * rb + fr) * PQ + 32 * ks + 8 * fq);
#pragma unroll
                for (int c2 = 0; c2 < 2; ++c2) { const bf16x8 bb = *(const LAS bf16x8*)(Sc + (16 * (cbw + c2) + fr) * PQ + 32 * ks + 8 * fq); va[c2] = MFMA16(a, bb, va[c2]); } }
#pragma unroll
            for (int c2 = 0; c2 < 2; ++c2) { v2u w; w.x = pk2(va[c2][0], va[c2][1]); w.y = pk2(va[c2][2], va[c2][3]); *(LAS v2u*)(VNt + (16 * (cbw + c2) + fr) * PT + 16 * rb + 4 * fq) = w; }
            __syncthreads();
        }
        {
            f32x4 oa[2] = {{0.f, 0.f, 0.f, 0.f}, {0.f, 0.f, 0.f, 0.f}};
#pragma unroll
            for (int ks = 0; ks < 4; ++ks) { const bf16x8 a = *(const LAS bf16x8*)(QEl + (16 * rb + fr) * PQ + 32 * ks + 8 * fq);
#pragma unroll
                for (int c2 = 0; c2 < 2; ++c2) { const bf16x8 bb = *(const LAS bf16x8*)(Sc + (16 * (cbw + c2) + fr) * PQ + 32 * ks + 8 * fq); oa[c2] = MFMA16(a, bb, oa[c2]); } }
#pragma unroll
            for (int ks = 0; ks < 2; ++ks) { const bf16x8 a = *(const LAS bf16x8*)(ATTl + (16 * rb + fr) * PT + 32 * ks + 8 * fq);
#pragma unroll
                for (int c2 = 0; c2 < 2; ++c2) { const bf16x8 bb = *(const LAS bf16x8*)(VNt + (16 * (cbw + c2) + fr) * PT + 32 * ks + 8 * fq); oa[c2] = MFMA16(a, bb, oa[c2]); } }
#pragma unroll
            for (int c2 = 0; c2 < 2; ++c2)
#pragma unroll
                for (int r = 0; r < 4; ++r) gO[(size_t)(n * 64 + 16 * rb + 4 * fq + r) * 2048 + 16 * (cbw + c2) + fr] = oa[c2][r];
        }
        {
#pragma unroll
            for (int cb = 0; cb < 4; ++cb) { if (DN) Sacc[cb] *= dlC; else Sacc[cb] *= dlV; }
#pragma unroll
            for (int ks = 0; ks < 2; ++ks) { const bf16x8 a = *(const LAS bf16x8*)(KDTl + (16 * wave + fr) * PT + 32 * ks + 8 * fq);
#pragma unroll
                for (int cb = 0; cb < 4; ++cb) { const bf16x8 bb = *(const LAS bf16x8*)(VNt + (16 * cb + fr) * PT + 32 * ks + 8 * fq); Sacc[cb] = MFMA16(a, bb, Sacc[cb]); } }
#pragma unroll
            for (int cb = 0; cb < 4; ++cb) { v2u w; w.x = pk2(Sacc[cb][0], Sacc[cb][1]); w.y = pk2(Sacc[cb][2], Sacc[cb][3]); *(LAS v2u*)(Sn + (16 * cb + fr) * PQ + 16 * wave + 4 * fq) = w; }
        }
        __syncthreads();
        if (n + 1 < 32) { SCAN_STORE(); dlC = sdl; dlV = sDL;
#pragma unroll
            for (int c2 = 0; c2 < 2; ++c2)
#pragma unroll
                for (int r = 0; r < 4; ++r) uC[c2][r] = DN ? uN[c2][r] : 0.f; }
        __syncthreads();
    }
#undef SCAN_LOAD
#undef SCAN_STORE
}

#ifndef CHUNK_DN
#define CHUNK_DN 1
#endif
#ifndef CHUNK_GLA
#define CHUNK_GLA 1
#endif
__device__ __forceinline__ void p2_prep(Frame& F) {
    const int gw = F.vcu * NWAVES + F.wave, NGW = F.G * NWAVES, lane = F.lane;
    const bf16* PROJ = (const bf16*)(F.ws + WS_PROJ); const float* PS = (const float*)(F.ws + WS_PSMALL);
    float* QF = (float*)(F.ws + WS_QF); float* KF = (float*)(F.ws + WS_KF); float* VF = (float*)(F.ws + WS_VF);
    float* EK = (float*)(F.ws + WS_EK); float* BETA = (float*)(F.ws + WS_BETA); float* GD = (float*)(F.ws + WS_G);
    const float* cw = F.in[I_DN_CONV];
#if !CHUNK_DN
    for (int id = gw; id < M * DN_H; id += NGW) {
        const int tg = id >> 4, h = id & 15, t = tg & (SEQ - 1), d0 = 2 * lane;
        float res[3][2];
#pragma unroll
        for (int p = 0; p < 3; ++p) { const int col = p * 2048 + h * 128 + d0; float y0 = 0.f, y1 = 0.f;
#pragma unroll
            for (int i = 0; i < 4; ++i) { const int tt = t - 3 + i; if (tt >= 0) { const unsigned xw = *(const GAS unsigned*)(PROJ + (size_t)(tg - 3 + i) * PN + PC_QKV + col);
                    const f32x2 w = *(const GAS f32x2*)(cw + (size_t)i * DN_QKV + col); y0 += w.x * bflo(xw); y1 += w.y * bfhi(xw); } }
            res[p][0] = silu_f(y0); res[p][1] = silu_f(y1); }
        const float sq = wave_sum(res[0][0] * res[0][0] + res[0][1] * res[0][1]), sk = wave_sum(res[1][0] * res[1][0] + res[1][1] * res[1][1]);
        const float iq = (1.0f / sqrtf(sq + EPS)) * 0.08838834764831845f, ik = 1.0f / sqrtf(sk + EPS);
        const size_t o = (size_t)tg * DN_KEY + h * 128 + d0;
        *(GAS f32x2*)(QF + o) = (f32x2){res[0][0] * iq, res[0][1] * iq}; *(GAS f32x2*)(KF + o) = (f32x2){res[1][0] * ik, res[1][1] * ik}; *(GAS f32x2*)(VF + o) = (f32x2){res[2][0], res[2][1]};
        if (lane == 0) { BETA[id] = sigmoid_f(PS[(size_t)tg * PSM + h]); GD[id] = -expf(F.in[I_DN_ALOG][h]) * softplus_f(PS[(size_t)tg * PSM + 16 + h] + F.in[I_DN_DTB][h]); }
    }
#else
    for (int ch = F.vcu; ch < BATCH * 32 * DN_H; ch += F.G) dn_prep_chunk(F, ch);
#endif
#if !CHUNK_GLA
    const float* wa2 = F.in[I_GL_WA2]; const float* ba = F.in[I_GL_BA];
    for (int id = gw; id < M * GL_H; id += NGW) {
        const int tg = id >> 3, h = id & 7, c = h * 128 + 2 * lane;
        f32x2 x = *(const GAS f32x2*)(ba + c);
#pragma unroll
        for (int r = 0; r < GL_RANK; ++r) { const float lr = PS[(size_t)tg * PSM + 32 + r]; const f32x2 w = *(const GAS f32x2*)(wa2 + (size_t)r * GL_KEY + c); x.x += lr * w.x; x.y += lr * w.y; }
        *(GAS f32x2*)(EK + (size_t)tg * GL_KEY + c) = (f32x2){expf(logsigmoid_f(x.x) * (1.f / 16.f)), expf(logsigmoid_f(x.y) * (1.f / 16.f))};
    }
#else
    for (int ch = F.vcu; ch < BATCH * 32 * GL_H; ch += F.G) gla_prep_chunk(F, ch);
#endif
}

__device__ __forceinline__ void p3_scan_naive(Frame& F, const int wg) {
    LAS float* sh = (LAS float*)(F.lds + RING_OFF);
    const int tid = F.tid;
    if (wg < 32) {
        const int sub = tid >> 8, tt = tid & 255, e = tt >> 1, half = tt & 1, bh = wg * 2 + sub, b = bh >> 4, h = bh & 15;
        const float* QF = (const float*)(F.ws + WS_QF); const float* KF = (const float*)(F.ws + WS_KF); const float* VF = (const float*)(F.ws + WS_VF);
        const float* BETA = (const float*)(F.ws + WS_BETA); const float* GD = (const float*)(F.ws + WS_G); float* ODN = (float*)(F.ws + WS_ODN);
        float S[64];
#pragma unroll
        for (int d = 0; d < 64; ++d) S[d] = 0.f;
        const float* KQ = (tt < 128) ? KF : QF;
        size_t o = (size_t)(b * SEQ) * DN_KEY + h * 128; int gi = (b * SEQ) * DN_H + h;
        float kqr = KQ[o + (tt & 127)], vr = VF[o + e], be = BETA[gi], gg = GD[gi];
        for (int t = 0; t < SEQ; ++t) {
            LAS float* kq = sh + ((t & 1) * 2 + sub) * 256;
            kq[tt] = kqr; const float v = vr, beta = be, decay = expf(gg); const size_t oc = o;
            if (t + 1 < SEQ) { o += DN_KEY; gi += DN_H; kqr = KQ[o + (tt & 127)]; vr = VF[o + e]; be = BETA[gi]; gg = GD[gi]; }
            __syncthreads();
            const LAS float* kp = kq + 64 * half; const LAS float* qp = kq + 128 + 64 * half;
            float ks0 = 0.f, ks1 = 0.f, ks2 = 0.f, ks3 = 0.f;
#pragma unroll
            for (int d = 0; d < 64; d += 4) { const f32x4 k4 = *(const LAS f32x4*)(kp + d); ks0 += k4.x * S[d]; ks1 += k4.y * S[d + 1]; ks2 += k4.z * S[d + 2]; ks3 += k4.w * S[d + 3]; }
            float ks = (ks0 + ks1) + (ks2 + ks3); ks += __shfl_xor(ks, 1);
            const float delta = beta * (v - decay * ks);
            float o0 = 0.f, o1 = 0.f, o2 = 0.f, o3 = 0.f;
#pragma unroll
            for (int d = 0; d < 64; d += 4) { const f32x4 k4 = *(const LAS f32x4*)(kp + d); const f32x4 q4 = *(const LAS f32x4*)(qp + d);
                S[d] = k4.x * delta + decay * S[d]; S[d + 1] = k4.y * delta + decay * S[d + 1]; S[d + 2] = k4.z * delta + decay * S[d + 2]; S[d + 3] = k4.w * delta + decay * S[d + 3];
                o0 += q4.x * S[d]; o1 += q4.y * S[d + 1]; o2 += q4.z * S[d + 2]; o3 += q4.w * S[d + 3]; }
            float ov = (o0 + o1) + (o2 + o3); ov += __shfl_xor(ov, 1);
            if (half == 0) ODN[oc + e] = ov;
        }
    } else if (wg < 64) {
        const int e = tid >> 1, half = tid & 1, bh = wg - 32, b = bh >> 3, h = bh & 7;
        const bf16* PROJ = (const bf16*)(F.ws + WS_PROJ); const float* EK = (const float*)(F.ws + WS_EK); float* OGLA = (float*)(F.ws + WS_OGLA);
        float S[64];
#pragma unroll
        for (int d = 0; d < 64; ++d) S[d] = 0.f;
        const int ee = tid & 127, role = tid >> 7;
        size_t tg = (size_t)b * SEQ;
        float a0 = (role == 0) ? EK[tg * GL_KEY + h * 128 + ee] : (role == 1) ? bf1(PROJ[tg * PN + PC_GK + h * 128 + ee]) : bf1(PROJ[tg * PN + PC_GQ + h * 128 + ee]) * 0.08838834764831845f;
        float vr = bf1(PROJ[tg * PN + PC_GV + h * 256 + e]);
        for (int t = 0; t < SEQ; ++t) {
            LAS float* buf = sh + (t & 1) * 384;
            if (role < 3) buf[tid] = a0;
            const float v = vr; const size_t tc = tg;
            if (t + 1 < SEQ) { ++tg; a0 = (role == 0) ? EK[tg * GL_KEY + h * 128 + ee] : (role == 1) ? bf1(PROJ[tg * PN + PC_GK + h * 128 + ee]) : bf1(PROJ[tg * PN + PC_GQ + h * 128 + ee]) * 0.08838834764831845f;
                vr = bf1(PROJ[tg * PN + PC_GV + h * 256 + e]); }
            __syncthreads();
            const LAS float* gp = buf + 64 * half;
            float o0 = 0.f, o1 = 0.f, o2 = 0.f, o3 = 0.f;
#pragma unroll
            for (int d = 0; d < 64; d += 4) { const f32x4 g4 = *(const LAS f32x4*)(gp + d); const f32x4 k4 = *(const LAS f32x4*)(gp + 128 + d); const f32x4 q4 = *(const LAS f32x4*)(gp + 256 + d);
                S[d] = g4.x * S[d] + k4.x * v; S[d + 1] = g4.y * S[d + 1] + k4.y * v; S[d + 2] = g4.z * S[d + 2] + k4.z * v; S[d + 3] = g4.w * S[d + 3] + k4.w * v;
                o0 += q4.x * S[d]; o1 += q4.y * S[d + 1]; o2 += q4.z * S[d + 2]; o3 += q4.w * S[d + 3]; }
            float ov = (o0 + o1) + (o2 + o3); ov += __shfl_xor(ov, 1);
            if (half == 0) OGLA[tc * GL_VAL + h * 256 + e] = ov;
        }
    }
}

__device__ __forceinline__ void p4_gated_norm(Frame& F) {
    const int gw = F.vcu * NWAVES + F.wave, NGW = F.G * NWAVES, lane = F.lane;
    const bf16* PROJ = (const bf16*)(F.ws + WS_PROJ); const float* ODN = (const float*)(F.ws + WS_ODN); const float* OGLA = (const float*)(F.ws + WS_OGLA);
    bf16* ONDN = (bf16*)(F.ws + WS_ONDN); bf16* ONGLA = (bf16*)(F.ws + WS_ONGLA);
    const f32x2 wd = *(const GAS f32x2*)(F.in[I_DN_NORM] + 2 * lane); const f32x4 wg = *(const GAS f32x4*)(F.in[I_GL_NORM] + 4 * lane);
    for (int tg = gw; tg < M; tg += NGW) {
        f32x2 v[16]; unsigned z[16]; f32x4 u[8]; v2u r[8];
#pragma unroll
        for (int h = 0; h < 16; ++h) { v[h] = *(const GAS f32x2*)(ODN + (size_t)tg * DN_VAL + h * 128 + 2 * lane); z[h] = *(const GAS unsigned*)(PROJ + (size_t)tg * PN + PC_Z + h * 128 + 2 * lane); }
#pragma unroll
        for (int h = 0; h < 8; ++h) { u[h] = *(const GAS f32x4*)(OGLA + (size_t)tg * GL_VAL + h * 256 + 4 * lane); r[h] = *(const GAS v2u*)(PROJ + (size_t)tg * PN + PC_GR + h * 256 + 4 * lane); }
#pragma unroll
        for (int h = 0; h < 16; ++h) { const float rstd = 1.0f / sqrtf(wave_sum(v[h].x * v[h].x + v[h].y * v[h].y) * (1.f / 128.f) + EPS);
            *(GAS unsigned*)(ONDN + (size_t)tg * DN_VAL + h * 128 + 2 * lane) = pk2(v[h].x * rstd * wd.x * silu_fast(bflo(z[h])), v[h].y * rstd * wd.y * silu_fast(bfhi(z[h]))); }
#pragma unroll
        for (int h = 0; h < 8; ++h) { const float rstd = 1.0f / sqrtf(wave_sum((u[h].x * u[h].x + u[h].y * u[h].y) + (u[h].z * u[h].z + u[h].w * u[h].w)) * (1.f / 256.f) + EPS);
            v2u ob; ob.x = pk2(u[h].x * rstd * wg.x * silu_fast(bflo(r[h].x)), u[h].y * rstd * wg.y * silu_fast(bfhi(r[h].x))); ob.y = pk2(u[h].z * rstd * wg.z * silu_fast(bflo(r[h].y)), u[h].w * rstd * wg.w * silu_fast(bfhi(r[h].y)));
            *(GAS v2u*)(ONGLA + (size_t)tg * GL_VAL + h * 256 + 4 * lane) = ob; }
    }
}

__device__ __forceinline__ void p9_glu_fixup(Frame& F) {
    bf16* HID = (bf16*)(F.ws + WS_HID); const float* GTAIL = (const float*)(F.ws + WS_GTAIL); const float* GHEAD = (const float*)(F.ws + WS_GHEAD); const float* UHEAD = (const float*)(F.ws + WS_UHEAD);
    const float* cw = F.in[I_FFN_CW]; const float* cb = F.in[I_FFN_CB];
    const int gt = F.vcu * (NWAVES * 64) + F.tid, NT = F.G * NWAVES * 64;
    constexpr int CG = DFF / 4;
    for (int id = gt; id < (M / 256) * 2 * CG; id += NT) {
        const int pm = id / (2 * CG), rr = (id / CG) & 1, c0 = 4 * (id % CG);
        const bool first = (pm & 7) == 0;
        const f32x4 z = (f32x4){0.f, 0.f, 0.f, 0.f};
        const f32x4 t0 = first ? z : *(const GAS f32x4*)(GTAIL + ((size_t)(first ? 0 : pm - 1) * 2 + 0) * DFF + c0), t1 = first ? z : *(const GAS f32x4*)(GTAIL + ((size_t)(first ? 0 : pm - 1) * 2 + 1) * DFF + c0);
        const f32x4 h0 = *(const GAS f32x4*)(GHEAD + ((size_t)pm * 2 + 0) * DFF + c0), h1 = *(const GAS f32x4*)(GHEAD + ((size_t)pm * 2 + 1) * DFF + c0);
        const f32x4 up = *(const GAS f32x4*)(UHEAD + ((size_t)pm * 2 + rr) * DFF + c0);
        const f32x4 w0 = *(const GAS f32x4*)(cw + c0), w1 = *(const GAS f32x4*)(cw + DFF + c0), w2 = *(const GAS f32x4*)(cw + 2 * DFF + c0), bb = *(const GAS f32x4*)(cb + c0);
        const f32x4 g2 = rr ? t1 : t0, g1 = rr ? h0 : t1, g0 = rr ? h1 : h0;
        const f32x4 y = bb + w0 * g2 + w1 * g1 + w2 * g0;
        v2u o; o.x = pk2(silu_fast(y.x) * up.x, silu_fast(y.y) * up.y); o.y = pk2(silu_fast(y.z) * up.z, silu_fast(y.w) * up.w);
        *(GAS v2u*)(HID + (size_t)(pm * 256 + rr) * DFF + c0) = o;
    }
}

#ifndef MK_ONE_LAUNCH
#define MK_ONE_LAUNCH 0
#endif
constexpr int N_PHASES = 12;
struct Args { const float* in[19]; float* out; unsigned char* ws; int ph_lo, ph_hi; };
__global__ void __launch_bounds__(NWAVES * 64, 2) mk_fwd(Args args) {
    extern __shared__ __attribute__((aligned(16))) unsigned char lds[];
    Frame F;
    F.lds = (LAS unsigned char*)lds;
    F.MISC = (volatile LAS unsigned*)(F.lds + MISC_OFF);
    F.tid = threadIdx.x; F.lane = F.tid & 63; F.wave = __builtin_amdgcn_readfirstlane(F.tid >> 6);
    F.G = gridDim.x; { const int bx = blockIdx.x; F.vcu = (F.G % 8 == 0) ? (bx % 8) * (F.G / 8) + bx / 8 : bx; }
    for (int u = F.tid; u < (LDS_BYTES - LDSCTL_OFF) / 4; u += NWAVES * 64) ((LAS unsigned*)(F.lds + LDSCTL_OFF))[u] = 0u;
    __syncthreads();
    if (F.tid == 0) { LAS unsigned long long* P = (LAS unsigned long long*)(F.lds + PTR_OFF);
#pragma unroll
        for (int i = 0; i < 19; ++i) P[i] = (unsigned long long)args.in[i];
        P[19] = (unsigned long long)args.out; P[20] = (unsigned long long)args.ws; }
    __syncthreads();
    frame_reload(F);
    XcdBarrier bar; bar.bar = (unsigned*)(F.ctl + CW_BAR); bar.x = 0; bar.st = nullptr;
    if (MK_ONE_LAUNCH) bar = xcd_barrier_post((unsigned*)(F.ctl + CW_BAR), F.MISC + 8);
    const int lo = args.ph_lo, hi = args.ph_hi;
#define IN(k) (lo <= (k) && (k) < hi)
#define SEAM(k) do { if (IN(k) && IN((k) + 1) && (k) != 7) xcd_barrier(bar); } while (0)

#ifndef PROBE_MASK
#define PROBE_MASK 0
#endif
#define RUN_PHASE(k, ...) do { if (IN(k)) { frame_reload(F); bf16* H = (bf16*)(F.ws + WS_H); bf16* PROJ = (bf16*)(F.ws + WS_PROJ); (void)H; (void)PROJ; __VA_ARGS__ } if ((PROBE_MASK >> (k)) & 1) { if (IN(k)) { frame_reload(F); bf16* H = (bf16*)(F.ws + WS_H); bf16* PROJ = (bf16*)(F.ws + WS_PROJ); (void)H; (void)PROJ; __VA_ARGS__ } } } while (0)
    RUN_PHASE(0, p0_prologue(F);); SEAM(0);
    RUN_PHASE(1,
        p1_skinny(F);
        pg8::Gemm g{H, (const bf16*)(F.ws + WS_WIN), M, PN, D}; pg8::StaticOrder S; S.init(M, PN, F.G, (int)blockIdx.x);
        pg8::Epi<pg8::EPI_BF16> E{PROJ, PN, nullptr, 0, nullptr, 0, nullptr, 0};
        pg8::gemm_phase<pg8::Epi<pg8::EPI_BF16>, pg8::StaticOrder, true, true>(F.lds + RING_OFF, g, S, E);
    ); SEAM(1);
    RUN_PHASE(2, p2_prep(F);); SEAM(2);
    RUN_PHASE(3,
        for (int task = F.vcu; task < 256; task += F.G) {
            if (task < 128) {
#if CHUNK_DN
                scan_task<true>(F, task >> 1, task & 1);
#else
                if (task < 32) p3_scan_naive(F, task);
#endif
            } else {
#if CHUNK_GLA
                scan_task<false>(F, (task - 128) >> 2, (task - 128) & 3);
#else
                if (task < 160) p3_scan_naive(F, task - 96);
#endif
            }
        }
    ); SEAM(3);
    RUN_PHASE(4, p4_gated_norm(F);); SEAM(4);
    RUN_PHASE(5,
        { pg8::Gemm g{(const bf16*)(F.ws + WS_ONDN), (const bf16*)(F.ws + WS_WBDN), M, D, DN_VAL}; pg8::StaticOrder S; S.init(M, D, F.G, (int)blockIdx.x);
          pg8::Epi<pg8::EPI_BRA> E{nullptr, 0, (float*)(F.ws + WS_TMP), D, nullptr, 0, PROJ + PC_GATE_DN, PN};
          pg8::gemm_phase<pg8::Epi<pg8::EPI_BRA>, pg8::StaticOrder, true, true>(F.lds + RING_OFF, g, S, E); }
        { pg8::Gemm g{(const bf16*)(F.ws + WS_ONGLA), (const bf16*)(F.ws + WS_WBGLA), M, D, GL_VAL}; pg8::StaticOrder S; S.init(M, D, F.G, (int)blockIdx.x);
          pg8::Epi<pg8::EPI_BRB> E{(bf16*)(F.ws + WS_MERGED), D, (float*)(F.ws + WS_TMP), D, nullptr, 0, PROJ + PC_GATE_GLA, PN};
          pg8::gemm_phase<pg8::Epi<pg8::EPI_BRB>, pg8::StaticOrder, true, true>(F.lds + RING_OFF, g, S, E); }
    ); SEAM(5);
    RUN_PHASE(6,
        pg8::Gemm g{(const bf16*)(F.ws + WS_MERGED), (const bf16*)(F.ws + WS_WOUT), M, D, D}; pg8::StaticOrder S; S.init(M, D, F.G, (int)blockIdx.x);
        pg8::EpiRes2 E{(float*)(F.ws + WS_X1), H, F.in[I_X], D, (unsigned long long*)(F.ws + WS_SSQ)};
        pg8::gemm_phase<pg8::EpiRes2, pg8::StaticOrder, true, true>(F.lds + RING_OFF, g, S, E);
    ); SEAM(6);
    RUN_PHASE(8,
        pg8::Gemm g{H, (const bf16*)(F.ws + WS_WFIN), M, NGU, D}; pg8::StaticOrder S; S.init(M, NGU, F.G, (int)blockIdx.x);
        pg8::EpiGlu E{(bf16*)(F.ws + WS_HID), DFF, F.in[I_FFN_CW], F.in[I_FFN_CB], DFF, (float*)(F.ws + WS_GTAIL), (float*)(F.ws + WS_GHEAD), (float*)(F.ws + WS_UHEAD), (LAS float*)(F.lds + XL_OFF), (const unsigned long long*)(F.ws + WS_SSQ)};
        pg8::gemm_phase<pg8::EpiGlu, pg8::StaticOrder, true, true>(F.lds + RING_OFF, g, S, E);
    ); SEAM(8);
    RUN_PHASE(9, p9_glu_fixup(F);); SEAM(9);
    RUN_PHASE(10,
        pg8::Gemm g{(const bf16*)(F.ws + WS_HID), (const bf16*)(F.ws + WS_WFOUT), M, D, DFF}; pg8::StaticOrder S; S.init(M, D, F.G, (int)blockIdx.x);
        pg8::Epi<pg8::EPI_RES> E{nullptr, 0, F.out, D, (const float*)(F.ws + WS_X1), D, nullptr, 0};
        pg8::gemm_phase<pg8::Epi<pg8::EPI_RES>, pg8::StaticOrder, true, true>(F.lds + RING_OFF, g, S, E);
    ); SEAM(10);
    if (IN(11)) { frame_reload(F); const int gw = F.vcu * NWAVES + F.wave, NGW = F.G * NWAVES;
        for (int m = gw; m < M; m += NGW) rms_row(F.out + (size_t)m * D, F.in[I_NORM_FIN], nullptr, F.out + (size_t)m * D, F.lane); }
#undef IN
#undef SEAM
}

extern "C" void kernel_launch(void* const* d_in, const int* in_sizes, int n_in, void* d_out, int out_size, void* d_ws, size_t ws_size, hipStream_t stream) {
    static int grid = 0;
    if (grid == 0) {
        if (n_in != 19 || in_sizes[0] != M * D || out_size != M * D || ws_size < WS_END) { fprintf(stderr, "kernel_launch: unexpected shapes: n_in %d in0 %d out %d ws %zu (need %zu)\n", n_in, n_in > 0 ? in_sizes[0] : -1, out_size, ws_size, (size_t)WS_END); grid = -1; return; }
        int dev = 0, cus = 0, per_cu = 0;
        if (hipGetDevice(&dev) != hipSuccess || hipDeviceGetAttribute(&cus, hipDeviceAttributeMultiprocessorCount, dev) != hipSuccess) { grid = -1; return; }
        if (hipFuncSetAttribute((const void*)mk_fwd, hipFuncAttributeMaxDynamicSharedMemorySize, LDS_BYTES) != hipSuccess) { fprintf(stderr, "kernel_launch: hipFuncSetAttribute failed\n"); grid = -1; return; }
        if (hipOccupancyMaxActiveBlocksPerMultiprocessor(&per_cu, (const void*)mk_fwd, NWAVES * 64, LDS_BYTES) != hipSuccess || per_cu < 1) fprintf(stderr, "kernel_launch: occupancy query says %d\n", per_cu);
        (void)hipGetLastError();
        grid = cus;
    }
    if (grid < 0) return;
    if (hipMemsetAsync((char*)d_ws + WS_CTL, 0, CTL_ZERO_BYTES, stream) != hipSuccess) return;
    Args a{};
    for (int i = 0; i < 19; ++i) a.in[i] = (const float*)d_in[i];
    a.out = (float*)d_out; a.ws = (unsigned char*)d_ws;
#if MK_ONE_LAUNCH
    a.ph_lo = 0; a.ph_hi = N_PHASES;
    hipLaunchKernelGGL(mk_fwd, dim3(grid), dim3(NWAVES * 64), LDS_BYTES, stream, a);
#else
    for (int p = 0; p < N_PHASES; ++p) { a.ph_lo = p; a.ph_hi = p + 1; hipLaunchKernelGGL(mk_fwd, dim3(grid), dim3(NWAVES * 64), LDS_BYTES, stream, a); }
#endif
}
```

Baseline: 4.398 ms.

## Pad GEMM leading dimensions and keep branch/residual intermediates in bf16

Adds a separate leading dimension to the GEMM descriptor. Weight and activation buffers (H, W_in, W_out, W_ffn_in, branch weights, merged and normed branch outputs) are laid out with row strides padded by 64 elements, so the power-of-two strides no longer pile loads onto the same memory channels and cache sets. The branch-A temporary becomes bf16 instead of fp32. The fp32 x1 residual copy is dropped, and the final FFN residual is read from the bf16 H buffer instead. This cuts epilogue traffic, but the residual stream now loses precision, and the workspace map has to be reshuffled to fit the padded strides.

```diff
diff --git a/kernel.hip b/kernel.hip
--- a/kernel.hip
+++ b/kernel.hip
@@ -15,7 +15,7 @@
 __host__ __device__ __forceinline__ int perm32(int rho) { const int n = rho >> 4, i = rho & 15; return 8 * (i >> 2) + 4 * n + (i & 3); }
 
 struct Unit { int pm, pn; };
-struct Gemm { const bf16_t* A; const bf16_t* Bt; int M, N, K; };
+struct Gemm { const bf16_t* A; const bf16_t* Bt; int M, N, K, ld; };
 
 struct StaticOrder {
     int nM, nN, nwg, G, c;
@@ -41,7 +41,7 @@
 enum { EPI_BF16 = 0, EPI_BRA = 1, EPI_BRB = 2, EPI_RES = 3 };
 template <int MODE> struct Epi {
     static constexpr bool PERM = true, AFTER_DRAIN = false;
-    bf16_t* Ob; int ldo; float* Of; int ldf; const float* R; int ldr; const bf16_t* Gt; int ldg;
+    bf16_t* Ob; int ldo; float* Of; int ldf; const bf16_t* Rb; int ldr; const bf16_t* Gt; int ldg; bf16_t* Tb; int ldt;
     __device__ __forceinline__ void operator()(const f32x4 (&acc)[2][2][4][2], const Unit& u, int wr, int wc, int fr, int fq) const {
         const int row0 = u.pm * BM + wr * 64 + fr, col0 = u.pn * BM + wc * 32 + 8 * fq;
 #pragma unroll
@@ -53,18 +53,20 @@
                     if (MODE == EPI_BRA || MODE == EPI_BRB) { const u32x4 g = *(const u32x4*)(Gt + row * ldg + col);
                         v0[0] *= sigm(bf_lo(g.x)); v0[1] *= sigm(bf_hi(g.x)); v0[2] *= sigm(bf_lo(g.y)); v0[3] *= sigm(bf_hi(g.y));
                         v1[0] *= sigm(bf_lo(g.z)); v1[1] *= sigm(bf_hi(g.z)); v1[2] *= sigm(bf_lo(g.w)); v1[3] *= sigm(bf_hi(g.w)); }
-                    if (MODE == EPI_BRB) { const float* t = Of + row * ldf + col; v0 += *(const f32x4*)t; v1 += *(const f32x4*)(t + 4); }
-                    if (MODE == EPI_RES) { const float* t = R + row * ldr + col; v0 += *(const f32x4*)t; v1 += *(const f32x4*)(t + 4); }
-                    if (MODE == EPI_BF16 || MODE == EPI_BRB) { u32x4 w; w.x = cvt_pk_bf16(v0[0], v0[1]); w.y = cvt_pk_bf16(v0[2], v0[3]); w.z = cvt_pk_bf16(v1[0], v1[1]); w.w = cvt_pk_bf16(v1[2], v1[3]);
-                        *(u32x4*)(Ob + row * ldo + col) = w; }
-                    else { float* o = Of + row * ldf + col; *(f32x4*)o = v0; *(f32x4*)(o + 4) = v1; } }
+                    if (MODE == EPI_BRB) { const u32x4 t = *(const u32x4*)(Tb + row * ldt + col);
+                        v0[0] += bf_lo(t.x); v0[1] += bf_hi(t.x); v0[2] += bf_lo(t.y); v0[3] += bf_hi(t.y); v1[0] += bf_lo(t.z); v1[1] += bf_hi(t.z); v1[2] += bf_lo(t.w); v1[3] += bf_hi(t.w); }
+                    if (MODE == EPI_RES) { const u32x4 t = *(const u32x4*)(Rb + row * ldr + col);
+                        v0[0] += bf_lo(t.x); v0[1] += bf_hi(t.x); v0[2] += bf_lo(t.y); v0[3] += bf_hi(t.y); v1[0] += bf_lo(t.z); v1[1] += bf_hi(t.z); v1[2] += bf_lo(t.w); v1[3] += bf_hi(t.w); }
+                    if (MODE == EPI_RES) { float* o = Of + row * ldf + col; *(f32x4*)o = v0; *(f32x4*)(o + 4) = v1; }
+                    else { u32x4 w; w.x = cvt_pk_bf16(v0[0], v0[1]); w.y = cvt_pk_bf16(v0[2], v0[3]); w.z = cvt_pk_bf16(v1[0], v1[1]); w.w = cvt_pk_bf16(v1[2], v1[3]);
+                        if (MODE == EPI_BRA) *(u32x4*)(Tb + row * ldt + col) = w; else *(u32x4*)(Ob + row * ldo + col) = w; } }
                 asm volatile("" ::: "memory"); }
     }
 };
 
 struct EpiRes2 {
     static constexpr bool PERM = true, AFTER_DRAIN = false;
-    float* X1; bf16_t* Xb; const float* R; int ld; unsigned long long* ssq;
+    bf16_t* Xb; const float* R; int ld; int ldb; unsigned long long* ssq;
     __device__ __forceinline__ void operator()(const f32x4 (&acc)[2][2][4][2], const Unit& u, int wr, int wc, int fr, int fq) const {
         const int row0 = u.pm * BM + wr * 64 + fr, col0 = u.pn * BM + wc * 32 + 8 * fq;
 #pragma unroll
@@ -74,9 +76,8 @@
 #pragma unroll
                 for (int bj = 0; bj < 2; ++bj) { const int col = col0 + bj * HALF; const float* t = R + row * ld + col;
                     const f32x4 v0 = acc[ai][bj][m][0] + *(const f32x4*)t, v1 = acc[ai][bj][m][1] + *(const f32x4*)(t + 4);
-                    float* o = X1 + row * ld + col; *(f32x4*)o = v0; *(f32x4*)(o + 4) = v1;
                     u32x4 w; w.x = cvt_pk_bf16(v0[0], v0[1]); w.y = cvt_pk_bf16(v0[2], v0[3]); w.z = cvt_pk_bf16(v1[0], v1[1]); w.w = cvt_pk_bf16(v1[2], v1[3]);
-                    *(u32x4*)(Xb + row * ld + col) = w;
+                    *(u32x4*)(Xb + row * ldb + col) = w;
                     ss += (v0[0] * v0[0] + v0[1] * v0[1]) + (v0[2] * v0[2] + v0[3] * v0[3]) + (v1[0] * v1[0] + v1[1] * v1[1]) + (v1[2] * v1[2] + v1[3] * v1[3]); }
                 ss += __shfl_xor(ss, 16); ss += __shfl_xor(ss, 32);
                 if (fq == 0) atomicAdd(ssq + row, (unsigned long long)(ss * 16777216.0f + 0.5f));
@@ -136,13 +137,13 @@
 template <class Epi, class Sched, bool ALIGN_EPI = false, bool SP2 = false>
 __device__ __forceinline__ void gemm_phase(PG8_LAS unsigned char* lds, const Gemm g, const Sched& S, const Epi& E) {
     const int tid = threadIdx.x, wid = __builtin_amdgcn_readfirstlane(tid >> 6), lane = tid & 63, wr = wid >> 2, wc = wid & 3, fr = lane & 15, fq = lane >> 4;
-    const int K = g.K, nt = K / BK;
+    const int K = g.K, nt = K / BK, LD = g.ld;
     unsigned voffA[2], voffB[2];
 #pragma unroll
     for (int i = 0; i < 2; ++i) { int R, C; stage_rc(tid * 16 + i * 8192, R, C); const int Rb = Epi::PERM ? ((R & ~31) + perm32(R & 31)) : R;
-        voffA[i] = (unsigned)(R * K + C) * 2u; voffB[i] = (unsigned)(Rb * K + C) * 2u; }
+        voffA[i] = (unsigned)(R * LD + C) * 2u; voffB[i] = (unsigned)(Rb * LD + C) * 2u; }
     const size_t kstep = (size_t)(BK * 2);
-    const size_t hstep = (size_t)HALF * K * 2;
+    const size_t hstep = (size_t)HALF * LD * 2;
     const size_t tstep = 2 * hstep;
     const unsigned ldsw = (unsigned)wid * 1024u;
     const int aoff = lds_byte(wr * 64 + fr, fq * 8), boff = lds_byte(wc * 32 + fr, fq * 8);
@@ -266,16 +267,17 @@
 
 constexpr size_t MiB = 1u << 20;
 constexpr size_t WS_CTL = 0, CTL_ZERO_BYTES = 1 * MiB;
-constexpr size_t WS_WIN = 1 * MiB, WS_WSM = 177 * MiB, WS_WBDN = 178 * MiB, WS_WBGLA = 194 * MiB, WS_WOUT = 210 * MiB, WS_WFIN = 242 * MiB, WS_WFOUT = 414 * MiB;
-constexpr size_t WS_H = 500 * MiB, WS_PROJ = 564 * MiB, WS_PSMALL = 916 * MiB;
-constexpr size_t WS_DW = 918 * MiB, WS_DQE = 950 * MiB, WS_DKT = 982 * MiB, WS_DAT = 1014 * MiB, WS_DU = 1030 * MiB, WS_DDL = 1094 * MiB;
-constexpr size_t WS_GQE = 1096 * MiB, WS_GKT = 1112 * MiB, WS_GAT = 1128 * MiB, WS_GVT = 1136 * MiB, WS_GDL = 1168 * MiB;
-constexpr size_t WS_EK = 1170 * MiB;
-constexpr size_t WS_QF = 918 * MiB, WS_KF = 982 * MiB, WS_VF = 1046 * MiB, WS_BETA = 1094 * MiB, WS_G = WS_BETA + 512 * 1024;
-constexpr size_t WS_ODN = 1208 * MiB, WS_OGLA = 1272 * MiB, WS_ONDN = 1336 * MiB, WS_ONGLA = 1368 * MiB, WS_END = 1400 * MiB;
-constexpr size_t WS_TMP = 918 * MiB, WS_MERGED = 1046 * MiB, WS_X1 = 1110 * MiB, WS_GU = WS_PROJ, WS_HID = WS_WIN;
-static_assert(WS_WIN + (size_t)PN * D * 2 <= WS_WSM && WS_WFIN + (size_t)NGU * D * 2 <= WS_WFOUT && WS_WFOUT + (size_t)D * DFF * 2 <= WS_H, "ws map (weights)");
-static_assert(WS_PROJ + (size_t)M * PN * 2 <= WS_PSMALL && WS_GU + (size_t)M * NGU * 2 <= WS_PSMALL && WS_HID + (size_t)M * DFF * 2 <= WS_WSM, "ws map (activations)");
+constexpr int LDK4 = D + 64, LDK2 = 2048 + 64;
+constexpr size_t WS_WIN = 1 * MiB, WS_WSM = 181 * MiB, WS_WBDN = 182 * MiB, WS_WBGLA = 199 * MiB, WS_WOUT = 216 * MiB, WS_WFIN = 249 * MiB, WS_WFOUT = 425 * MiB;
+constexpr size_t WS_H = 511 * MiB, WS_PROJ = 577 * MiB, WS_PSMALL = 929 * MiB;
+constexpr size_t WS_DW = 931 * MiB, WS_DQE = 963 * MiB, WS_DKT = 995 * MiB, WS_DAT = 1027 * MiB, WS_DU = 1043 * MiB, WS_DDL = 1107 * MiB;
+constexpr size_t WS_GQE = 1108 * MiB, WS_GKT = 1124 * MiB, WS_GAT = 1140 * MiB, WS_GVT = 1148 * MiB, WS_GDL = 1180 * MiB;
+constexpr size_t WS_EK = 1181 * MiB;
+constexpr size_t WS_QF = 931 * MiB, WS_KF = 995 * MiB, WS_VF = 1059 * MiB, WS_BETA = 1107 * MiB, WS_G = WS_BETA + 512 * 1024;
+constexpr size_t WS_ODN = 1213 * MiB, WS_OGLA = 1277 * MiB, WS_ONDN = 1341 * MiB, WS_ONGLA = 1375 * MiB, WS_END = 1409 * MiB;
+constexpr size_t WS_TMP = 931 * MiB, WS_MERGED = 1059 * MiB, WS_X1 = 1125 * MiB, WS_GU = WS_PROJ, WS_HID = WS_WIN;
+static_assert(WS_WIN + (size_t)PN * LDK4 * 2 <= WS_WSM && WS_WBDN + (size_t)D * LDK2 * 2 <= WS_WBGLA && WS_WOUT + (size_t)D * LDK4 * 2 <= WS_WFIN && WS_WFIN + (size_t)NGU * LDK4 * 2 <= WS_WFOUT && WS_WFOUT + (size_t)D * DFF * 2 <= WS_H && WS_H + (size_t)M * LDK4 * 2 <= WS_PROJ, "ws map (weights)");
+static_assert(WS_PROJ + (size_t)M * PN * 2 <= WS_PSMALL && WS_HID + (size_t)M * DFF * 2 <= WS_WSM && WS_MERGED + (size_t)M * LDK4 * 2 <= WS_X1 && WS_ONDN + (size_t)M * LDK2 * 2 <= WS_ONGLA && WS_ONGLA + (size_t)M * LDK2 * 2 <= WS_END, "ws map (activations)");
 static_assert(WS_X1 + (size_t)M * D * 4 <= WS_ONDN, "ws map (x1)");
 constexpr size_t WS_GTAIL = WS_MERGED, WS_GHEAD = WS_MERGED + 4 * MiB, WS_UHEAD = WS_MERGED + 8 * MiB;
 constexpr size_t WS_SSQ = WS_CTL + 256 * 1024;
@@ -453,17 +455,17 @@
     for (int it = gw; it < NITEMS; it += NGW) {
         int r = it;
         if (r < I_IN) { const int kb = r / NB_IN, nb = r % NB_IN, n0 = 32 * nb; const int sn0 = n0 + (n0 >= PC_GATE_DN ? 48 : (n0 >= PC_GQ ? 32 : 0));
-            transpose_item(F.in[I_W_IN], IN_COLS, 64 * kb, sn0, WIN, D, n0, scr, F.lane, nullptr); continue; } r -= I_IN;
-        if (r < I_SM) { const int kb = r >> 1, nb = r & 1; transpose_item(F.in[I_W_IN], IN_COLS, 64 * kb, nb ? 14368 : 8192, WSM, D, 32 * nb, scr, F.lane, nullptr); continue; } r -= I_SM;
-        if (r < I_BR) { const int kb = r / (D / 32), nb = r % (D / 32); transpose_item(F.in[I_W_BDN], D, 64 * kb, 32 * nb, WBDN, 2048, 32 * nb, scr, F.lane, nullptr); continue; } r -= I_BR;
-        if (r < I_BR) { const int kb = r / (D / 32), nb = r % (D / 32); transpose_item(F.in[I_W_BGLA], D, 64 * kb, 32 * nb, WBGLA, 2048, 32 * nb, scr, F.lane, nullptr); continue; } r -= I_BR;
-        if (r < I_OUT) { const int kb = r / (D / 32), nb = r % (D / 32); transpose_item(F.in[I_W_OUT], D, 64 * kb, 32 * nb, WOUT, D, 32 * nb, scr, F.lane, nullptr); continue; } r -= I_OUT;
+            transpose_item(F.in[I_W_IN], IN_COLS, 64 * kb, sn0, WIN, LDK4, n0, scr, F.lane, nullptr); continue; } r -= I_IN;
+        if (r < I_SM) { const int kb = r >> 1, nb = r & 1; transpose_item(F.in[I_W_IN], IN_COLS, 64 * kb, nb ? 14368 : 8192, WSM, LDK4, 32 * nb, scr, F.lane, nullptr); continue; } r -= I_SM;
+        if (r < I_BR) { const int kb = r / (D / 32), nb = r % (D / 32); transpose_item(F.in[I_W_BDN], D, 64 * kb, 32 * nb, WBDN, LDK2, 32 * nb, scr, F.lane, nullptr); continue; } r -= I_BR;
+        if (r < I_BR) { const int kb = r / (D / 32), nb = r % (D / 32); transpose_item(F.in[I_W_BGLA], D, 64 * kb, 32 * nb, WBGLA, LDK2, 32 * nb, scr, F.lane, nullptr); continue; } r -= I_BR;
+        if (r < I_OUT) { const int kb = r / (D / 32), nb = r % (D / 32); transpose_item(F.in[I_W_OUT], D, 64 * kb, 32 * nb, WOUT, LDK4, 32 * nb, scr, F.lane, nullptr); continue; } r -= I_OUT;
         if (r < I_FI) { const int kb = r / NB_FI, nb = r % NB_FI, n0 = 32 * nb, j = n0 >> 8, i = n0 & 255; const int sn0 = (i < 128) ? (128 * j + i) : (DFF + 128 * j + (i - 128));
-            transpose_item(F.in[I_W_FIN], NGU, 64 * kb, sn0, WFIN, D, n0, scr, F.lane, F.in[I_NORM_FFN]); continue; } r -= I_FI;
+            transpose_item(F.in[I_W_FIN], NGU, 64 * kb, sn0, WFIN, LDK4, n0, scr, F.lane, F.in[I_NORM_FFN]); continue; } r -= I_FI;
         { const int kb = r / (D / 32), nb = r % (D / 32); transpose_item(F.in[I_W_FOUT], D, 64 * kb, 32 * nb, WFOUT, DFF, 32 * nb, scr, F.lane, nullptr); }
     }
     bf16* H = (bf16*)(F.ws + WS_H);
-    for (int m = gw; m < M; m += NGW) rms_row(F.in[I_X] + (size_t)m * D, F.in[I_NORM_MIX], H + (size_t)m * D, nullptr, F.lane);
+    for (int m = gw; m < M; m += NGW) rms_row(F.in[I_X] + (size_t)m * D, F.in[I_NORM_MIX], H + (size_t)m * LDK4, nullptr, F.lane);
 }
 
 __device__ __forceinline__ void p1_skinny(Frame& F) {
@@ -471,13 +473,13 @@
     const int lane = F.lane, fr = lane & 15, fq = lane >> 4;
     for (int t = (int)blockIdx.x + F.G * F.wave; t < M / 16; t += F.G * NWAVES) {
         const int row0 = 16 * t;
-        const bf16* ap = H + (size_t)(row0 + fr) * D + 8 * fq; const bf16* bp = WSM + (size_t)fr * D + 8 * fq;
+        const bf16* ap = H + (size_t)(row0 + fr) * LDK4 + 8 * fq; const bf16* bp = WSM + (size_t)fr * LDK4 + 8 * fq;
         f32x4 acc[4] = {{0.f, 0.f, 0.f, 0.f}, {0.f, 0.f, 0.f, 0.f}, {0.f, 0.f, 0.f, 0.f}, {0.f, 0.f, 0.f, 0.f}};
 #pragma unroll 4
         for (int kk = 0; kk < D / 32; ++kk) {
             const bf16x8 a = *(const GAS bf16x8*)(ap + kk * 32);
 #pragma unroll
-            for (int cb = 0; cb < 4; ++cb) { const bf16x8 b = *(const GAS bf16x8*)(bp + (size_t)cb * 16 * D + kk * 32); acc[cb] = __builtin_amdgcn_mfma_f32_16x16x32_bf16(a, b, acc[cb], 0, 0, 0); }
+            for (int cb = 0; cb < 4; ++cb) { const bf16x8 b = *(const GAS bf16x8*)(bp + (size_t)cb * 16 * LDK4 + kk * 32); acc[cb] = __builtin_amdgcn_mfma_f32_16x16x32_bf16(a, b, acc[cb], 0, 0, 0); }
         }
 #pragma unroll
         for (int cb = 0; cb < 4; ++cb)
@@ -915,11 +917,11 @@
         for (int h = 0; h < 8; ++h) { u[h] = *(const GAS f32x4*)(OGLA + (size_t)tg * GL_VAL + h * 256 + 4 * lane); r[h] = *(const GAS v2u*)(PROJ + (size_t)tg * PN + PC_GR + h * 256 + 4 * lane); }
 #pragma unroll
         for (int h = 0; h < 16; ++h) { const float rstd = 1.0f / sqrtf(wave_sum(v[h].x * v[h].x + v[h].y * v[h].y) * (1.f / 128.f) + EPS);
-            *(GAS unsigned*)(ONDN + (size_t)tg * DN_VAL + h * 128 + 2 * lane) = pk2(v[h].x * rstd * wd.x * silu_fast(bflo(z[h])), v[h].y * rstd * wd.y * silu_fast(bfhi(z[h]))); }
+            *(GAS unsigned*)(ONDN + (size_t)tg * LDK2 + h * 128 + 2 * lane) = pk2(v[h].x * rstd * wd.x * silu_fast(bflo(z[h])), v[h].y * rstd * wd.y * silu_fast(bfhi(z[h]))); }
 #pragma unroll
         for (int h = 0; h < 8; ++h) { const float rstd = 1.0f / sqrtf(wave_sum((u[h].x * u[h].x + u[h].y * u[h].y) + (u[h].z * u[h].z + u[h].w * u[h].w)) * (1.f / 256.f) + EPS);
             v2u ob; ob.x = pk2(u[h].x * rstd * wg.x * silu_fast(bflo(r[h].x)), u[h].y * rstd * wg.y * silu_fast(bfhi(r[h].x))); ob.y = pk2(u[h].z * rstd * wg.z * silu_fast(bflo(r[h].y)), u[h].w * rstd * wg.w * silu_fast(bfhi(r[h].y)));
-            *(GAS v2u*)(ONGLA + (size_t)tg * GL_VAL + h * 256 + 4 * lane) = ob; }
+            *(GAS v2u*)(ONGLA + (size_t)tg * LDK2 + h * 256 + 4 * lane) = ob; }
     }
 }
 
@@ -976,8 +978,8 @@
     RUN_PHASE(0, p0_prologue(F);); SEAM(0);
     RUN_PHASE(1,
         p1_skinny(F);
-        pg8::Gemm g{H, (const bf16*)(F.ws + WS_WIN), M, PN, D}; pg8::StaticOrder S; S.init(M, PN, F.G, (int)blockIdx.x);
-        pg8::Epi<pg8::EPI_BF16> E{PROJ, PN, nullptr, 0, nullptr, 0, nullptr, 0};
+        pg8::Gemm g{H, (const bf16*)(F.ws + WS_WIN), M, PN, D, LDK4}; pg8::StaticOrder S; S.init(M, PN, F.G, (int)blockIdx.x);
+        pg8::Epi<pg8::EPI_BF16> E{PROJ, PN, nullptr, 0, nullptr, 0, nullptr, 0, nullptr, 0};
         pg8::gemm_phase<pg8::Epi<pg8::EPI_BF16>, pg8::StaticOrder, true, true>(F.lds + RING_OFF, g, S, E);
     ); SEAM(1);
     RUN_PHASE(2, p2_prep(F);); SEAM(2);
@@ -1000,27 +1002,27 @@
     ); SEAM(3);
     RUN_PHASE(4, p4_gated_norm(F);); SEAM(4);
     RUN_PHASE(5,
-        { pg8::Gemm g{(const bf16*)(F.ws + WS_ONDN), (const bf16*)(F.ws + WS_WBDN), M, D, DN_VAL}; pg8::StaticOrder S; S.init(M, D, F.G, (int)blockIdx.x);
-          pg8::Epi<pg8::EPI_BRA> E{nullptr, 0, (float*)(F.ws + WS_TMP), D, nullptr, 0, PROJ + PC_GATE_DN, PN};
+        { pg8::Gemm g{(const bf16*)(F.ws + WS_ONDN), (const bf16*)(F.ws + WS_WBDN), M, D, DN_VAL, LDK2}; pg8::StaticOrder S; S.init(M, D, F.G, (int)blockIdx.x);
+          pg8::Epi<pg8::EPI_BRA> E{nullptr, 0, nullptr, 0, nullptr, 0, PROJ + PC_GATE_DN, PN, (bf16*)(F.ws + WS_TMP), D};
           pg8::gemm_phase<pg8::Epi<pg8::EPI_BRA>, pg8::StaticOrder, true, true>(F.lds + RING_OFF, g, S, E); }
-        { pg8::Gemm g{(const bf16*)(F.ws + WS_ONGLA), (const bf16*)(F.ws + WS_WBGLA), M, D, GL_VAL}; pg8::StaticOrder S; S.init(M, D, F.G, (int)blockIdx.x);
-          pg8::Epi<pg8::EPI_BRB> E{(bf16*)(F.ws + WS_MERGED), D, (float*)(F.ws + WS_TMP), D, nullptr, 0, PROJ + PC_GATE_GLA, PN};
+        { pg8::Gemm g{(const bf16*)(F.ws + WS_ONGLA), (const bf16*)(F.ws + WS_WBGLA), M, D, GL_VAL, LDK2}; pg8::StaticOrder S; S.init(M, D, F.G, (int)blockIdx.x);
+          pg8::Epi<pg8::EPI_BRB> E{(bf16*)(F.ws + WS_MERGED), LDK4, nullptr, 0, nullptr, 0, PROJ + PC_GATE_GLA, PN, (bf16*)(F.ws + WS_TMP), D};
           pg8::gemm_phase<pg8::Epi<pg8::EPI_BRB>, pg8::StaticOrder, true, true>(F.lds + RING_OFF, g, S, E); }
     ); SEAM(5);
     RUN_PHASE(6,
-        pg8::Gemm g{(const bf16*)(F.ws + WS_MERGED), (const bf16*)(F.ws + WS_WOUT), M, D, D}; pg8::StaticOrder S; S.init(M, D, F.G, (int)blockIdx.x);
-        pg8::EpiRes2 E{(float*)(F.ws + WS_X1), H, F.in[I_X], D, (unsigned long long*)(F.ws + WS_SSQ)};
+        pg8::Gemm g{(const bf16*)(F.ws + WS_MERGED), (const bf16*)(F.ws + WS_WOUT), M, D, D, LDK4}; pg8::StaticOrder S; S.init(M, D, F.G, (int)blockIdx.x);
+        pg8::EpiRes2 E{H, F.in[I_X], D, LDK4, (unsigned long long*)(F.ws + WS_SSQ)};
         pg8::gemm_phase<pg8::EpiRes2, pg8::StaticOrder, true, true>(F.lds + RING_OFF, g, S, E);
     ); SEAM(6);
     RUN_PHASE(8,
-        pg8::Gemm g{H, (const bf16*)(F.ws + WS_WFIN), M, NGU, D}; pg8::StaticOrder S; S.init(M, NGU, F.G, (int)blockIdx.x);
+        pg8::Gemm g{H, (const bf16*)(F.ws + WS_WFIN), M, NGU, D, LDK4}; pg8::StaticOrder S; S.init(M, NGU, F.G, (int)blockIdx.x);
         pg8::EpiGlu E{(bf16*)(F.ws + WS_HID), DFF, F.in[I_FFN_CW], F.in[I_FFN_CB], DFF, (float*)(F.ws + WS_GTAIL), (float*)(F.ws + WS_GHEAD), (float*)(F.ws + WS_UHEAD), (LAS float*)(F.lds + XL_OFF), (const unsigned long long*)(F.ws + WS_SSQ)};
         pg8::gemm_phase<pg8::EpiGlu, pg8::StaticOrder, true, true>(F.lds + RING_OFF, g, S, E);
     ); SEAM(8);
     RUN_PHASE(9, p9_glu_fixup(F);); SEAM(9);
     RUN_PHASE(10,
-        pg8::Gemm g{(const bf16*)(F.ws + WS_HID), (const bf16*)(F.ws + WS_WFOUT), M, D, DFF}; pg8::StaticOrder S; S.init(M, D, F.G, (int)blockIdx.x);
-        pg8::Epi<pg8::EPI_RES> E{nullptr, 0, F.out, D, (const float*)(F.ws + WS_X1), D, nullptr, 0};
+        pg8::Gemm g{(const bf16*)(F.ws + WS_HID), (const bf16*)(F.ws + WS_WFOUT), M, D, DFF, DFF}; pg8::StaticOrder S; S.init(M, D, F.G, (int)blockIdx.x);
+        pg8::Epi<pg8::EPI_RES> E{nullptr, 0, F.out, D, H, LDK4, nullptr, 0, nullptr, 0};
         pg8::gemm_phase<pg8::Epi<pg8::EPI_RES>, pg8::StaticOrder, true, true>(F.lds + RING_OFF, g, S, E);
     ); SEAM(10);
     if (IN(11)) { frame_reload(F); const int gw = F.vcu * NWAVES + F.wave, NGW = F.G * NWAVES;
```

Result: no change. 4.322 ms (-1.7%).
